# Performance work log

Hardware: AMD Instinct MI355X
Metric: run time of the kernel (lower is better)

## Reference

```python
"""One layer of a chunk-causal hybrid streaming-encoder trunk (Griffin-style parallel gated merge).

Inputs:
  x    (BATCH, SEQ, D_MODEL)        residual stream
  mem  (BATCH, MEM_TOKENS, D_MODEL) fixed memory tokens (shared by all layers)
  per-layer parameters, each with a leading DEPTH axis.
Output:
  (BATCH, SEQ, D_MODEL)

Layer:  h = RMSNorm(x)
        u = h @ w_in   (single combined projection, columns partitioned into
                        [rnn x | rnn gate | q | k | v | attn gate | mem q | mem gate | merge gates])
        A: causal depthwise conv(4) -> RG-LRU (associative scan), times SiLU gate
        B: chunked band attention (own chunk + 8 previous chunks), QK-norm,
           learned clipped relative-position bias, times SiLU gate
        M: cross-attention into RMSNorm(mem), QK-norm, times SiLU gate
        y = sum_b sigmoid(gate_b) * (branch_b @ w_proj_b);   x + y @ w_out
"""
import jax, jax.numpy as jnp
from jax import lax
import numpy as np

D_MODEL = 1024
BATCH = 16
SEQ = 4096
DEPTH = 1

CHUNK = 64
N_PAST_CHUNKS = 8
BAND_CHUNKS = N_PAST_CHUNKS + 1
D_RNN = 1024
RNN_BLOCKS = 8
RNN_BLOCK_DIM = D_RNN // RNN_BLOCKS
CONV_WIDTH = 4
LRU_C = 8.0
ATT_HEADS = 8
ATT_HEAD_DIM = 128
D_ATT = ATT_HEADS * ATT_HEAD_DIM
MAX_REL = 256
MEM_TOKENS = 256
MEM_HEADS = 4
MEM_HEAD_DIM = 256
D_MEM = MEM_HEADS * MEM_HEAD_DIM
N_BRANCHES = 3
D_IN = 2 * D_RNN + 4 * D_ATT + 2 * D_MEM + N_BRANCHES * D_MODEL
EPS = 1e-6
NEG_INF = -1e30


def _rmsnorm(x, g):
    xf = x.astype(jnp.float32)
    y = xf * lax.rsqrt(jnp.mean(xf * xf, axis=-1, keepdims=True) + EPS)
    return (y * g.astype(jnp.float32)).astype(x.dtype)


def _split_columns(u):
    sizes = (D_RNN, D_RNN, D_ATT, D_ATT, D_ATT, D_ATT, D_MEM, D_MEM, N_BRANCHES * D_MODEL)
    points = [int(p) for p in np.cumsum(sizes)[:-1]]
    return jnp.split(u, points, axis=-1)


def _rglru_branch(xr, conv_w, conv_b, wa, ba, wx, bx, lam):
    B, S, _ = xr.shape
    xc = lax.conv_general_dilated(
        xr, conv_w[:, None, :], window_strides=(1,), padding=[(CONV_WIDTH - 1, 0)],
        dimension_numbers=("NWC", "WIO", "NWC"), feature_group_count=D_RNN) + conv_b
    xb = xc.reshape(B, S, RNN_BLOCKS, RNN_BLOCK_DIM)
    r = jax.nn.sigmoid(jnp.einsum("bsni,nij->bsnj", xb, wa).reshape(B, S, D_RNN) + ba)
    i = jax.nn.sigmoid(jnp.einsum("bsni,nij->bsnj", xb, wx).reshape(B, S, D_RNN) + bx)
    log_a = -LRU_C * r.astype(jnp.float32) * jax.nn.softplus(-lam.astype(jnp.float32))
    a = jnp.exp(log_a)
    b = jnp.sqrt(-jnp.expm1(2.0 * log_a)) * (i * xc).astype(jnp.float32)

    def combine(left, right):
        a1, b1 = left
        a2, b2 = right
        return a1 * a2, a2 * b1 + b2

    _, h = lax.associative_scan(combine, (a, b), axis=1)
    return h.astype(xr.dtype)


def _chunk_band_attention(q, k, v, q_norm_g, k_norm_g, rel_bias):
    B, S, _ = q.shape
    n_chunks = S // CHUNK
    past = N_PAST_CHUNKS * CHUNK
    band = BAND_CHUNKS * CHUNK
    q = _rmsnorm(q.reshape(B, S, ATT_HEADS, ATT_HEAD_DIM), q_norm_g)
    k = _rmsnorm(k.reshape(B, S, ATT_HEADS, ATT_HEAD_DIM), k_norm_g)
    v = v.reshape(B, S, ATT_HEADS, ATT_HEAD_DIM)
    kp = jnp.pad(k, ((0, 0), (past, 0), (0, 0), (0, 0)))
    vp = jnp.pad(v, ((0, 0), (past, 0), (0, 0), (0, 0)))
    dist = jnp.arange(CHUNK)[:, None] + past - jnp.arange(band)[None, :]
    bias = rel_bias[:, jnp.clip(dist, -MAX_REL, MAX_REL) + MAX_REL].astype(jnp.float32)
    scale = ATT_HEAD_DIM ** -0.5

    def one_chunk(c):
        start = c * CHUNK
        qc = lax.dynamic_slice_in_dim(q, start, CHUNK, axis=1)
        kc = lax.dynamic_slice_in_dim(kp, start, band, axis=1)
        vc = lax.dynamic_slice_in_dim(vp, start, band, axis=1)
        s = jnp.einsum("bqhd,bkhd->bhqk", qc, kc).astype(jnp.float32) * scale + bias
        kpos = start - past + jnp.arange(band)
        s = jnp.where(kpos[None, None, None, :] >= 0, s, NEG_INF)
        p = jax.nn.softmax(s, axis=-1).astype(vc.dtype)
        return jnp.einsum("bhqk,bkhd->bqhd", p, vc)

    o = lax.map(one_chunk, jnp.arange(n_chunks))
    return o.transpose(1, 0, 2, 3, 4).reshape(B, S, D_ATT)


def _memory_attention(qm, mem_n, w_mem_kv, q_norm_g, k_norm_g):
    B, S, _ = qm.shape
    M = mem_n.shape[1]
    q = _rmsnorm(qm.reshape(B, S, MEM_HEADS, MEM_HEAD_DIM), q_norm_g)
    km, vm = jnp.split(mem_n @ w_mem_kv, 2, axis=-1)
    k = _rmsnorm(km.reshape(B, M, MEM_HEADS, MEM_HEAD_DIM), k_norm_g)
    v = vm.reshape(B, M, MEM_HEADS, MEM_HEAD_DIM)
    s = jnp.einsum("bshd,bmhd->bhsm", q, k).astype(jnp.float32) * (MEM_HEAD_DIM ** -0.5)
    p = jax.nn.softmax(s, axis=-1).astype(v.dtype)
    return jnp.einsum("bhsm,bmhd->bshd", p, v).reshape(B, S, D_MEM)


def _layer(x, mem, norm_g, mem_norm_g, w_in, b_merge, conv_w, conv_b, lru_wa, lru_ba,
           lru_wx, lru_bx, lru_lambda, q_norm_g, k_norm_g, rel_bias, w_mem_kv,
           mem_q_norm_g, mem_k_norm_g, w_proj_rnn, w_proj_att, w_proj_mem, w_out):
    B, S, _ = x.shape
    h = _rmsnorm(x, norm_g)
    xr, gr, q, k, v, ga, qm, gm, gmerge = _split_columns(h @ w_in)
    y_rnn = (_rglru_branch(xr, conv_w, conv_b, lru_wa, lru_ba, lru_wx, lru_bx, lru_lambda)
             * jax.nn.silu(gr)) @ w_proj_rnn
    y_att = (_chunk_band_attention(q, k, v, q_norm_g, k_norm_g, rel_bias)
             * jax.nn.silu(ga)) @ w_proj_att
    y_mem = (_memory_attention(qm, _rmsnorm(mem, mem_norm_g), w_mem_kv, mem_q_norm_g, mem_k_norm_g)
             * jax.nn.silu(gm)) @ w_proj_mem
    g = jax.nn.sigmoid(gmerge + b_merge).reshape(B, S, N_BRANCHES, D_MODEL)
    y = g[:, :, 0] * y_rnn + g[:, :, 1] * y_att + g[:, :, 2] * y_mem
    return x + y @ w_out


def setup_inputs(seed: int = 0) -> dict:
    key = jax.random.key(seed)
    ks = jax.random.split(key, 24)
    f32 = jnp.float32

    def nrm(k, shape, scale):
        return jax.random.normal(k, (DEPTH,) + shape, f32) * scale

    a8 = jax.random.uniform(ks[12], (DEPTH, D_RNN), f32, 0.9, 0.999)
    a = a8 ** (1.0 / LRU_C)
    lru_lambda = jnp.log(a) - jnp.log1p(-a)
    return {
        "x": jax.random.normal(ks[0], (BATCH, SEQ, D_MODEL), f32),
        "mem": jax.random.normal(ks[1], (BATCH, MEM_TOKENS, D_MODEL), f32),
        "norm_g": 1.0 + nrm(ks[2], (D_MODEL,), 0.05),
        "mem_norm_g": 1.0 + nrm(ks[3], (D_MODEL,), 0.05),
        "w_in": nrm(ks[4], (D_MODEL, D_IN), D_MODEL ** -0.5),
        "b_merge": nrm(ks[5], (N_BRANCHES * D_MODEL,), 0.01),
        "conv_w": nrm(ks[6], (CONV_WIDTH, D_RNN), CONV_WIDTH ** -0.5),
        "conv_b": nrm(ks[7], (D_RNN,), 0.01),
        "lru_wa": nrm(ks[8], (RNN_BLOCKS, RNN_BLOCK_DIM, RNN_BLOCK_DIM), RNN_BLOCK_DIM ** -0.5),
        "lru_ba": nrm(ks[9], (D_RNN,), 0.01),
        "lru_wx": nrm(ks[10], (RNN_BLOCKS, RNN_BLOCK_DIM, RNN_BLOCK_DIM), RNN_BLOCK_DIM ** -0.5),
        "lru_bx": nrm(ks[11], (D_RNN,), 0.01),
        "lru_lambda": lru_lambda,
        "q_norm_g": 1.0 + nrm(ks[13], (ATT_HEAD_DIM,), 0.05),
        "k_norm_g": 1.0 + nrm(ks[14], (ATT_HEAD_DIM,), 0.05),
        "rel_bias": nrm(ks[15], (ATT_HEADS, 2 * MAX_REL + 1), 0.1),
        "w_mem_kv": nrm(ks[16], (D_MODEL, 2 * D_MEM), D_MODEL ** -0.5),
        "mem_q_norm_g": 1.0 + nrm(ks[17], (MEM_HEAD_DIM,), 0.05),
        "mem_k_norm_g": 1.0 + nrm(ks[18], (MEM_HEAD_DIM,), 0.05),
        "w_proj_rnn": nrm(ks[19], (D_RNN, D_MODEL), D_RNN ** -0.5),
        "w_proj_att": nrm(ks[20], (D_ATT, D_MODEL), D_ATT ** -0.5),
        "w_proj_mem": nrm(ks[21], (D_MEM, D_MODEL), D_MEM ** -0.5),
        "w_out": nrm(ks[22], (D_MODEL, D_MODEL), D_MODEL ** -0.5),
    }


def reference(x, mem, norm_g, mem_norm_g, w_in, b_merge, conv_w, conv_b, lru_wa, lru_ba,
              lru_wx, lru_bx, lru_lambda, q_norm_g, k_norm_g, rel_bias, w_mem_kv,
              mem_q_norm_g, mem_k_norm_g, w_proj_rnn, w_proj_att, w_proj_mem, w_out):
    for l in range(DEPTH):
        x = _layer(x, mem, norm_g[l], mem_norm_g[l], w_in[l], b_merge[l], conv_w[l], conv_b[l],
                   lru_wa[l], lru_ba[l], lru_wx[l], lru_bx[l], lru_lambda[l], q_norm_g[l],
                   k_norm_g[l], rel_bias[l], w_mem_kv[l], mem_q_norm_g[l], mem_k_norm_g[l],
                   w_proj_rnn[l], w_proj_att[l], w_proj_mem[l], w_out[l])
    return x
```

## Files before the change

kernel.hip:

```cpp
#include <hip/hip_runtime.h>
#include <hip/hip_cooperative_groups.h>
#include <cstdio>
#include <cstddef>
namespace cg = cooperative_groups;

#define DI __device__ __forceinline__
typedef unsigned short u16;
using bf16x8 = __attribute__((ext_vector_type(8))) short;
using f32x4  = __attribute__((ext_vector_type(4))) float;
using f32x16 = __attribute__((ext_vector_type(16))) float;
using u32x4  = __attribute__((ext_vector_type(4))) unsigned;

constexpr int SEQ = 4096;
constexpr int GB = 4;
constexpr int NPASS = 4;
constexpr int TOK = GB * SEQ;
constexpr int SMEM_BYTES = 147456;
constexpr int T_TR = 2816 + 1024 + 512 + 64;
constexpr int T_ROWS = 8192 + 512;
constexpr float EPS = 1e-6f;

constexpr unsigned long long ACT = (unsigned long long)TOK * 1024 * 2;
constexpr unsigned long long OFF_wt_in = 0ull;
constexpr unsigned long long OFF_wt_prnn = OFF_wt_in + ((11264ull*1024*2 + 255ull) & ~255ull);
constexpr unsigned long long OFF_wt_patt = OFF_wt_prnn + ((1024ull*1024*2 + 255ull) & ~255ull);
constexpr unsigned long long OFF_wt_pmem = OFF_wt_patt + ((1024ull*1024*2 + 255ull) & ~255ull);
constexpr unsigned long long OFF_wt_out = OFF_wt_pmem + ((1024ull*1024*2 + 255ull) & ~255ull);
constexpr unsigned long long OFF_wt_memkv = OFF_wt_out + ((1024ull*1024*2 + 255ull) & ~255ull);
constexpr unsigned long long OFF_wt_a = OFF_wt_memkv + ((2048ull*1024*2 + 255ull) & ~255ull);
constexpr unsigned long long OFF_wt_x = OFF_wt_a + ((8ull*128*128*2 + 255ull) & ~255ull);
constexpr unsigned long long OFF_h = OFF_wt_x + ((8ull*128*128*2 + 255ull) & ~255ull);
constexpr unsigned long long OFF_mem_n = OFF_h + ((65536ull*1024*2 + 255ull) & ~255ull);
constexpr unsigned long long OFF_memk = OFF_mem_n + ((4096ull*1024*2 + 255ull) & ~255ull);
constexpr unsigned long long OFF_memvt = OFF_memk + ((4096ull*1024*2 + 255ull) & ~255ull);
constexpr unsigned long long OFF_xr = OFF_memvt + ((4096ull*1024*2 + 255ull) & ~255ull);
constexpr unsigned long long OFF_grs = OFF_xr + ((ACT + 255ull) & ~255ull);
constexpr unsigned long long OFF_qn = OFF_grs + ((ACT + 255ull) & ~255ull);
constexpr unsigned long long OFF_kn = OFF_qn + ((ACT + 255ull) & ~255ull);
constexpr unsigned long long OFF_vt = OFF_kn + ((ACT + 255ull) & ~255ull);
constexpr unsigned long long OFF_gas = OFF_vt + ((ACT + 255ull) & ~255ull);
constexpr unsigned long long OFF_qm = OFF_gas + ((ACT + 255ull) & ~255ull);
constexpr unsigned long long OFF_gms = OFF_qm + ((ACT + 255ull) & ~255ull);
constexpr unsigned long long OFF_gsig = OFF_gms + ((ACT + 255ull) & ~255ull);
constexpr unsigned long long OFF_hloc = OFF_gsig + ((ACT*3 + 255ull) & ~255ull);
constexpr unsigned long long OFF_cuma = OFF_hloc + ((ACT*2 + 255ull) & ~255ull);
constexpr unsigned long long OFF_chA = OFF_cuma + ((ACT*2 + 255ull) & ~255ull);
constexpr unsigned long long OFF_chH = OFF_chA + (((unsigned long long)GB*64*1024*4 + 255ull) & ~255ull);
constexpr unsigned long long OFF_rnn_g = OFF_chH + (((unsigned long long)GB*64*1024*4 + 255ull) & ~255ull);
constexpr unsigned long long OFF_att_g = OFF_rnn_g + ((ACT + 255ull) & ~255ull);
constexpr unsigned long long OFF_mem_g = OFF_att_g + ((ACT + 255ull) & ~255ull);
constexpr unsigned long long OFF_y = OFF_mem_g + ((ACT + 255ull) & ~255ull);
constexpr unsigned long long OFF_bar = OFF_y + ((ACT + 255ull) & ~255ull);
constexpr unsigned long long WS_NEED = OFF_bar + 256ull;
DI unsigned char* oq(unsigned char* w) { asm volatile("" : "+s"(w)); return w; }
struct Params {
  const float *x, *mem, *norm_g, *mem_norm_g, *w_in, *b_merge, *conv_w, *conv_b, *lru_wa, *lru_ba, *lru_wx, *lru_bx,
      *lru_lambda, *q_norm_g, *k_norm_g, *rel_bias, *w_mem_kv, *mem_q_norm_g, *mem_k_norm_g, *w_proj_rnn, *w_proj_att,
      *w_proj_mem, *w_out;
  float* out;
  unsigned char* ws;
  int step_lo, step_hi;
  DI u16* wt_in() const { return (u16*)(ws + OFF_wt_in); }
  DI u16* wt_prnn() const { return (u16*)(ws + OFF_wt_prnn); }
  DI u16* wt_patt() const { return (u16*)(ws + OFF_wt_patt); }
  DI u16* wt_pmem() const { return (u16*)(ws + OFF_wt_pmem); }
  DI u16* wt_out() const { return (u16*)(ws + OFF_wt_out); }
  DI u16* wt_memkv() const { return (u16*)(ws + OFF_wt_memkv); }
  DI u16* wt_a() const { return (u16*)(ws + OFF_wt_a); }
  DI u16* wt_x() const { return (u16*)(ws + OFF_wt_x); }
  DI u16* h() const { return (u16*)(ws + OFF_h); }
  DI u16* mem_n() const { return (u16*)(ws + OFF_mem_n); }
  DI u16* memk() const { return (u16*)(ws + OFF_memk); }
  DI u16* memvt() const { return (u16*)(ws + OFF_memvt); }
  DI u16* xr() const { return (u16*)(ws + OFF_xr); }
  DI u16* grs() const { return (u16*)(ws + OFF_grs); }
  DI u16* qn() const { return (u16*)(ws + OFF_qn); }
  DI u16* kn() const { return (u16*)(ws + OFF_kn); }
  DI u16* vt() const { return (u16*)(ws + OFF_vt); }
  DI u16* gas() const { return (u16*)(ws + OFF_gas); }
  DI u16* qm() const { return (u16*)(ws + OFF_qm); }
  DI u16* gms() const { return (u16*)(ws + OFF_gms); }
  DI u16* gsig() const { return (u16*)(ws + OFF_gsig); }
  DI u16* hloc() const { return (u16*)(ws + OFF_hloc); }
  DI u16* ytmp() const { return (u16*)(ws + OFF_hloc); }
  DI u16* cuma() const { return (u16*)(ws + OFF_cuma); }
  DI float* chA() const { return (float*)(ws + OFF_chA); }
  DI float* chH() const { return (float*)(ws + OFF_chH); }
  DI u16* rnn_g() const { return (u16*)(ws + OFF_rnn_g); }
  DI u16* att_g() const { return (u16*)(ws + OFF_att_g); }
  DI u16* mem_g() const { return (u16*)(ws + OFF_mem_g); }
  DI u16* y() const { return (u16*)(ws + OFF_y); }
};

DI void fast_barrier(unsigned* ctr, unsigned target) {
  asm volatile("s_waitcnt vmcnt(0)" ::: "memory");
  __syncthreads();
  if (__builtin_amdgcn_workitem_id_x() == 0) {
    __builtin_amdgcn_fence(__ATOMIC_RELEASE, "agent");
    asm volatile("s_waitcnt vmcnt(0)" ::: "memory");
    (void)__hip_atomic_fetch_add(ctr, 1u, __ATOMIC_RELAXED, __HIP_MEMORY_SCOPE_AGENT);
    unsigned sp = 0;
    while (__hip_atomic_load(ctr, __ATOMIC_RELAXED, __HIP_MEMORY_SCOPE_AGENT) < target) {
      __builtin_amdgcn_s_sleep(1);
      if (++sp > (1u << 24)) break;
    }
    __builtin_amdgcn_fence(__ATOMIC_ACQUIRE, "agent");
    asm volatile("s_waitcnt vmcnt(0)" ::: "memory");
  }
  __syncthreads();
}
DI int get_tid() { int t = __builtin_amdgcn_workitem_id_x(); asm volatile("" : "+v"(t)); return t; }
typedef float f32x2_t __attribute__((ext_vector_type(2)));
typedef __bf16 bf16x2_t __attribute__((ext_vector_type(2)));
DI unsigned pack2(float a, float b) { f32x2_t v = {a, b}; return __builtin_bit_cast(unsigned, __builtin_convertvector(v, bf16x2_t)); }
DI u16 f2bf(float x) { return (u16)(pack2(x, x) & 0xffffu); }
DI float bf2f(u16 b) { return __uint_as_float(((unsigned)b) << 16); }
DI float sigm(float v) { return __builtin_amdgcn_rcpf(1.f + __builtin_amdgcn_exp2f(-1.4426950408889634f * v)); }
DI float silu(float v) { return v * sigm(v); }
DI uint4 pack8(const float* v) { uint4 r; r.x = pack2(v[0], v[1]); r.y = pack2(v[2], v[3]); r.z = pack2(v[4], v[5]); r.w = pack2(v[6], v[7]); return r; }
DI void unpack8(uint4 r, float* v) {
  v[0] = __uint_as_float(r.x << 16); v[1] = __uint_as_float(r.x & 0xffff0000u);
  v[2] = __uint_as_float(r.y << 16); v[3] = __uint_as_float(r.y & 0xffff0000u);
  v[4] = __uint_as_float(r.z << 16); v[5] = __uint_as_float(r.z & 0xffff0000u);
  v[6] = __uint_as_float(r.w << 16); v[7] = __uint_as_float(r.w & 0xffff0000u);
}

template <bool PANEL>
DI void transpose_tile(const float* __restrict__ src, int R, int C, u16* __restrict__ dst, int tr, int tc, float* tile) {
  const int tid = get_tid();
  __syncthreads();
#pragma unroll
  for (int i = 0; i < 2; ++i) {
    const int r = (tid >> 4) + 32 * i, c4 = (tid & 15) * 4;
    const float4 v = *(const float4*)(src + (size_t)(tr * 64 + r) * C + tc * 64 + c4);
    tile[r * 65 + c4 + 0] = v.x; tile[r * 65 + c4 + 1] = v.y; tile[r * 65 + c4 + 2] = v.z; tile[r * 65 + c4 + 3] = v.w;
  }
  __syncthreads();
  {
    const int c = tid >> 3, r8 = (tid & 7) * 8;
    float v[8];
#pragma unroll
    for (int j = 0; j < 8; ++j) v[j] = tile[(r8 + j) * 65 + c];
    if (PANEL) *(uint4*)(dst + ((size_t)tr * C + tc * 64 + c) * 64 + r8) = pack8(v);
    else *(uint4*)(dst + (size_t)(tc * 64 + c) * R + tr * 64 + r8) = pack8(v);
  }
}

DI void rms_row(const float* __restrict__ src, const float* __restrict__ g, u16* __restrict__ dst, size_t ROWS, size_t r) {
  const int lane = get_tid() & 63;
  float4 v[4];
  float ss = 0.f;
#pragma unroll
  for (int i = 0; i < 4; ++i) {
    v[i] = *(const float4*)(src + i * 256 + lane * 4);
    ss += v[i].x * v[i].x + v[i].y * v[i].y + v[i].z * v[i].z + v[i].w * v[i].w;
  }
#pragma unroll
  for (int o = 32; o >= 1; o >>= 1) ss += __shfl_xor(ss, o);
  const float rstd = rsqrtf(ss * (1.f / 1024.f) + EPS);
#pragma unroll
  for (int i = 0; i < 4; ++i) {
    const float4 gg = *(const float4*)(g + i * 256 + lane * 4);
    uint2 o;
    o.x = pack2(v[i].x * rstd * gg.x, v[i].y * rstd * gg.y);
    o.y = pack2(v[i].z * rstd * gg.z, v[i].w * rstd * gg.w);
    *(uint2*)(dst + ((size_t)(i * 4 + (lane >> 4)) * ROWS + r) * 64 + (lane & 15) * 4) = o;
  }
}

DI void step_prep(const Params& p, unsigned char* smem) {
  float* tile = (float*)smem;
  for (int it = blockIdx.x; it < T_TR + T_ROWS; it += gridDim.x) {
    if (it < T_TR) {
      int j = it;
      if (j < 2816) { transpose_tile<true>(p.w_in, 1024, 11264, p.wt_in(), j % 16, j / 16, tile); continue; }
      j -= 2816;
      if (j < 1024) {
        const int k = j >> 8, jj = j & 255;
        const float* s = k == 0 ? p.w_proj_rnn : k == 1 ? p.w_proj_att : k == 2 ? p.w_proj_mem : p.w_out;
        u16* d = k == 0 ? p.wt_prnn() : k == 1 ? p.wt_patt() : k == 2 ? p.wt_pmem() : p.wt_out();
        transpose_tile<true>(s, 1024, 1024, d, jj % 16, jj / 16, tile);
        continue;
      }
      j -= 1024;
      if (j < 512) { transpose_tile<true>(p.w_mem_kv, 1024, 2048, p.wt_memkv(), j % 16, j / 16, tile); continue; }
      j -= 512;
      {
        const int mat = j >> 5, jj = j & 31, n = jj >> 2, tr = (jj >> 1) & 1, tc = jj & 1;
        transpose_tile<false>((mat ? p.lru_wx : p.lru_wa) + n * 16384, 128, 128, (mat ? p.wt_x() : p.wt_a()) + n * 16384, tr, tc, tile);
      }
    } else {
      const int r = (it - T_TR) * 8 + (get_tid() >> 6);
      if (r < 65536) rms_row(p.x + (size_t)r * 1024, p.norm_g, p.h(), 65536, r);
      else { const int m = r - 65536; rms_row(p.mem + (size_t)m * 1024, p.mem_norm_g, p.mem_n(), 4096, m); }
    }
  }
}

DI void zero_acc(f32x16 (&acc)[2][4]) {
#pragma unroll
  for (int a = 0; a < 2; ++a)
#pragma unroll
    for (int b = 0; b < 4; ++b)
#pragma unroll
      for (int r = 0; r < 16; ++r) acc[a][b][r] = 0.f;
}

DI void gemm_kloop(const u16* __restrict__ A, size_t aks, const u16* __restrict__ Bt, size_t bks, int K, f32x16 (&acc)[2][4],
                   unsigned char* smem) {
  u16* sA = (u16*)smem;
  const int tid = get_tid(), lane = tid & 63, wave = tid >> 6, wm = wave >> 1, wn = wave & 1;
  const int lr = tid >> 3, lc = (tid & 7) * 8;
  const u16* ga = A + (size_t)lr * 64 + lc;
  const u16* gb = Bt + (size_t)lr * 64 + lc;
  constexpr size_t sa64 = 4096, sb64 = 4096;
  u32x4 ra0 = *(const u32x4*)(ga), ra1 = *(const u32x4*)(ga + sa64), ra2 = *(const u32x4*)(ga + 2 * sa64), ra3 = *(const u32x4*)(ga + 3 * sa64);
  u32x4 rb0 = *(const u32x4*)(gb), rb1 = *(const u32x4*)(gb + sb64), rb2 = *(const u32x4*)(gb + 2 * sb64), rb3 = *(const u32x4*)(gb + 3 * sb64);
  const int nk = K >> 6;
  const int pa_off = (wm * 64 + (lane & 31)) * 72 + (lane >> 5) * 8;
  const int pb_off = 18432 + (wn * 128 + (lane & 31)) * 72 + (lane >> 5) * 8;
  const int wa_off = lr * 72 + lc;
  const int wb_off = 18432 + lr * 72 + lc;
  __syncthreads();
  {
    u16* d = sA + wa_off;
    *(u32x4*)(d) = ra0; *(u32x4*)(d + 64 * 72) = ra1; *(u32x4*)(d + 128 * 72) = ra2; *(u32x4*)(d + 192 * 72) = ra3;
    d = sA + wb_off;
    *(u32x4*)(d) = rb0; *(u32x4*)(d + 64 * 72) = rb1; *(u32x4*)(d + 128 * 72) = rb2; *(u32x4*)(d + 192 * 72) = rb3;
  }
  if (nk > 1) {
    ga += aks; gb += bks;
    ra0 = *(const u32x4*)(ga); ra1 = *(const u32x4*)(ga + sa64); ra2 = *(const u32x4*)(ga + 2 * sa64); ra3 = *(const u32x4*)(ga + 3 * sa64);
    rb0 = *(const u32x4*)(gb); rb1 = *(const u32x4*)(gb + sb64); rb2 = *(const u32x4*)(gb + 2 * sb64); rb3 = *(const u32x4*)(gb + 3 * sb64);
  }
  __syncthreads();
  for (int kt = 0; kt < nk; ++kt) {
    const int cur = (kt & 1) * 36864, nxt = 36864 - cur;
    const bool wr = kt + 1 < nk, ld = kt + 2 < nk;
    if (ld) { ga += aks; gb += bks; }
    const u16* pa = sA + cur + pa_off;
    const u16* pb = sA + cur + pb_off;
    u16* da = sA + nxt + wa_off;
    u16* db = sA + nxt + wb_off;
#pragma unroll
    for (int s = 0; s < 4; ++s) {
      if (wr) {
        if (s == 0) { *(u32x4*)(da) = ra0; *(u32x4*)(da + 64 * 72) = ra1; }
        if (s == 1) { *(u32x4*)(da + 128 * 72) = ra2; *(u32x4*)(da + 192 * 72) = ra3; }
        if (s == 2) { *(u32x4*)(db) = rb0; *(u32x4*)(db + 64 * 72) = rb1; }
        if (s == 3) { *(u32x4*)(db + 128 * 72) = rb2; *(u32x4*)(db + 192 * 72) = rb3; }
      }
      if (ld) {
        if (s == 0) { ra0 = *(const u32x4*)(ga); ra1 = *(const u32x4*)(ga + sa64); }
        if (s == 1) { ra2 = *(const u32x4*)(ga + 2 * sa64); ra3 = *(const u32x4*)(ga + 3 * sa64); }
        if (s == 2) { rb0 = *(const u32x4*)(gb); rb1 = *(const u32x4*)(gb + sb64); }
        if (s == 3) { rb2 = *(const u32x4*)(gb + 2 * sb64); rb3 = *(const u32x4*)(gb + 3 * sb64); }
      }
      const bf16x8 a0 = *(const bf16x8*)(pa + s * 16);
      const bf16x8 a1 = *(const bf16x8*)(pa + 32 * 72 + s * 16);
      const bf16x8 b0 = *(const bf16x8*)(pb + s * 16);
      const bf16x8 b1 = *(const bf16x8*)(pb + 32 * 72 + s * 16);
      const bf16x8 b2 = *(const bf16x8*)(pb + 64 * 72 + s * 16);
      const bf16x8 b3 = *(const bf16x8*)(pb + 96 * 72 + s * 16);
      acc[0][0] = __builtin_amdgcn_mfma_f32_32x32x16_bf16(a0, b0, acc[0][0], 0, 0, 0);
      acc[0][1] = __builtin_amdgcn_mfma_f32_32x32x16_bf16(a0, b1, acc[0][1], 0, 0, 0);
      acc[0][2] = __builtin_amdgcn_mfma_f32_32x32x16_bf16(a0, b2, acc[0][2], 0, 0, 0);
      acc[0][3] = __builtin_amdgcn_mfma_f32_32x32x16_bf16(a0, b3, acc[0][3], 0, 0, 0);
      acc[1][0] = __builtin_amdgcn_mfma_f32_32x32x16_bf16(a1, b0, acc[1][0], 0, 0, 0);
      acc[1][1] = __builtin_amdgcn_mfma_f32_32x32x16_bf16(a1, b1, acc[1][1], 0, 0, 0);
      acc[1][2] = __builtin_amdgcn_mfma_f32_32x32x16_bf16(a1, b2, acc[1][2], 0, 0, 0);
      acc[1][3] = __builtin_amdgcn_mfma_f32_32x32x16_bf16(a1, b3, acc[1][3], 0, 0, 0);
      __builtin_amdgcn_sched_barrier(0);
    }
    __syncthreads();
  }
}

template <typename F>
DI void wave_epilogue(const f32x16 (&acc)[2][4], unsigned char* smem, F f) {
  const int tid = get_tid(), lane = tid & 63, wave = tid >> 6;
  float* sW = (float*)smem + wave * (32 * 132);
#pragma unroll
  for (int mi = 0; mi < 2; ++mi) {
#pragma unroll
    for (int ni = 0; ni < 4; ++ni)
#pragma unroll
      for (int r = 0; r < 16; ++r) {
        const int row = (r & 3) + 8 * (r >> 2) + 4 * (lane >> 5);
        sW[row * 132 + ni * 32 + (lane & 31)] = acc[mi][ni][r];
      }
    __builtin_amdgcn_fence(__ATOMIC_RELEASE, "wavefront");
    __builtin_amdgcn_fence(__ATOMIC_ACQUIRE, "wavefront");
    f(mi, sW);
    __builtin_amdgcn_fence(__ATOMIC_RELEASE, "wavefront");
    __builtin_amdgcn_fence(__ATOMIC_ACQUIRE, "wavefront");
  }
}

template <typename F>
DI void slab_rows(const float* sW, F f) {
  const int lane = get_tid() & 63, rsub = lane >> 3, chunk = lane & 7;
#pragma unroll
  for (int i = 0; i < 4; ++i)
#pragma unroll
    for (int hf = 0; hf < 2; ++hf) {
      const int row = i * 8 + rsub, c = hf * 64 + chunk * 8;
      float v[8];
      const float4 a = *(const float4*)(sW + row * 132 + c), b = *(const float4*)(sW + row * 132 + c + 4);
      v[0] = a.x; v[1] = a.y; v[2] = a.z; v[3] = a.w; v[4] = b.x; v[5] = b.y; v[6] = b.z; v[7] = b.w;
      f(row, c, v, i);
    }
}

DI void slab_store_transposed(const float* sW, u16* __restrict__ dst, size_t ldd) {
  const int lane = get_tid() & 63;
#pragma unroll
  for (int dd = 0; dd < 2; ++dd)
#pragma unroll
    for (int j = 0; j < 4; ++j) {
      const int d = lane + 64 * dd;
      float v[8];
#pragma unroll
      for (int e = 0; e < 8; ++e) v[e] = sW[(j * 8 + e) * 132 + d];
      *(uint4*)(dst + (size_t)d * ldd + j * 8) = pack8(v);
    }
}

DI void step_memkv(const Params& p, unsigned char* smem) {
  for (int t = blockIdx.x; t < 16 * 8; t += gridDim.x) {
    const int mt = t % 16, nt = t / 16;
    f32x16 acc[2][4];
    zero_acc(acc);
    gemm_kloop(p.mem_n() + (size_t)mt * 256 * 64, (size_t)4096 * 64, p.wt_memkv() + (size_t)nt * 256 * 64, (size_t)2048 * 64, 1024, acc, smem);
    const int wave = get_tid() >> 6, wm = wave >> 1, wn = wave & 1;
    wave_epilogue(acc, smem, [&](int mi, const float* sW) {
      const int r0 = wm * 64 + mi * 32;
      if (nt < 4) {
        u16* dst = p.memk() + ((size_t)mt * 256 + r0) * 1024 + nt * 256 + wn * 128;
        slab_rows(sW, [&](int row, int c, const float* v, int i_) { *(uint4*)(dst + (size_t)row * 1024 + c) = pack8(v); });
      } else {
        const int hh = nt - 4;
        slab_store_transposed(sW, p.memvt() + ((size_t)(mt * 4 + hh) * 256 + wn * 128) * 256 + r0, 256);
      }
    });
  }
}

DI void memk_norm_row(const Params& p, int row) {
  const int lane = get_tid() & 63;
  u16* ptr = p.memk() + (size_t)row * 1024 + lane * 16;
  float v[16];
  unpack8(*(const uint4*)ptr, v);
  unpack8(*(const uint4*)(ptr + 8), v + 8);
  float ss = 0.f;
#pragma unroll
  for (int e = 0; e < 16; ++e) ss += v[e] * v[e];
#pragma unroll
  for (int o = 1; o <= 8; o <<= 1) ss += __shfl_xor(ss, o);
  const float sc = rsqrtf(ss * (1.f / 256.f) + EPS);
  const float* g = p.mem_k_norm_g + (lane & 15) * 16;
#pragma unroll
  for (int e = 0; e < 16; ++e) v[e] *= sc * g[e];
  *(uint4*)ptr = pack8(v);
  *(uint4*)(ptr + 8) = pack8(v + 8);
}

DI void step_gemm1(const Params& p, int pass, bool first, unsigned char* smem) {
  if (pass == 0 && first) {
    for (int it = blockIdx.x; it < 512; it += gridDim.x) memk_norm_row(p, it * 8 + (get_tid() >> 6));
  }
  const u16* A = p.h() + (size_t)pass * TOK * 64;
  constexpr int MT = TOK / 256;
  for (int t = blockIdx.x; t < MT * 44; t += gridDim.x) {
    const int mt = t % MT, nt = t / MT;
    f32x16 acc[2][4];
    zero_acc(acc);
    gemm_kloop(A + (size_t)mt * 256 * 64, (size_t)65536 * 64, p.wt_in() + (size_t)nt * 256 * 64, (size_t)11264 * 64, 1024, acc, smem);
    const int wave = get_tid() >> 6, wm = wave >> 1, wn = wave & 1;
    const int seg = nt >> 2, cb = (nt & 3) * 256 + wn * 128;
    wave_epilogue(acc, smem, [&](int mi, const float* sW) {
      const size_t rowbase = (size_t)mt * 256 + wm * 64 + mi * 32;
      if (seg == 0 || seg == 6) {
        u16* dst = (seg == 0 ? p.xr() : p.qm()) + rowbase * 1024 + cb;
        slab_rows(sW, [&](int row, int c, const float* v, int i_) { *(uint4*)(dst + (size_t)row * 1024 + c) = pack8(v); });
      } else if (seg == 1 || seg == 5 || seg == 7) {
        u16* dst = (seg == 1 ? p.grs() : seg == 5 ? p.gas() : p.gms()) + rowbase * 1024 + cb;
        slab_rows(sW, [&](int row, int c, const float* v, int i_) {
          float o[8];
#pragma unroll
          for (int e = 0; e < 8; ++e) o[e] = silu(v[e]);
          *(uint4*)(dst + (size_t)row * 1024 + c) = pack8(o);
        });
      } else if (seg == 2 || seg == 3) {
        float ss[4] = {0.f, 0.f, 0.f, 0.f};
        slab_rows(sW, [&](int row, int c, const float* v, int i_) {
#pragma unroll
          for (int e = 0; e < 8; ++e) ss[i_] += v[e] * v[e];
        });
        float sc[4];
#pragma unroll
        for (int q_ = 0; q_ < 4; ++q_) {
          float t_ = ss[q_];
          t_ += __shfl_xor(t_, 1); t_ += __shfl_xor(t_, 2); t_ += __shfl_xor(t_, 4);
          sc[q_] = rsqrtf(t_ * (1.f / 128.f) + EPS) * (seg == 2 ? 0.08838834764831845f * 1.4426950408889634f : 1.f);
        }
        const float* g = seg == 2 ? p.q_norm_g : p.k_norm_g;
        u16* dst = (seg == 2 ? p.qn() : p.kn()) + rowbase * 1024 + cb;
        slab_rows(sW, [&](int row, int c, const float* v, int i_) {
          float o[8];
          const float4 g0 = *(const float4*)(g + c), g1 = *(const float4*)(g + c + 4);
          const float s_ = sc[i_];
          o[0] = v[0] * s_ * g0.x; o[1] = v[1] * s_ * g0.y; o[2] = v[2] * s_ * g0.z; o[3] = v[3] * s_ * g0.w;
          o[4] = v[4] * s_ * g1.x; o[5] = v[5] * s_ * g1.y; o[6] = v[6] * s_ * g1.z; o[7] = v[7] * s_ * g1.w;
          *(uint4*)(dst + (size_t)row * 1024 + c) = pack8(o);
        });
      } else if (seg == 4) {
        const int bl = mt >> 4, s0 = (mt & 15) * 256 + wm * 64 + mi * 32, hh = cb >> 7;
        slab_store_transposed(sW, p.vt() + (size_t)(bl * 8 + hh) * 128 * 4096 + s0, 4096);
      } else {
        const int gc = (nt - 32) * 256 + wn * 128;
        const float* bm = p.b_merge + gc;
        u16* dst = p.gsig() + rowbase * 3072 + gc;
        slab_rows(sW, [&](int row, int c, const float* v, int i_) {
          float o[8];
          const float4 b0 = *(const float4*)(bm + c), b1 = *(const float4*)(bm + c + 4);
          o[0] = sigm(v[0] + b0.x); o[1] = sigm(v[1] + b0.y); o[2] = sigm(v[2] + b0.z); o[3] = sigm(v[3] + b0.w);
          o[4] = sigm(v[4] + b1.x); o[5] = sigm(v[5] + b1.y); o[6] = sigm(v[6] + b1.z); o[7] = sigm(v[7] + b1.w);
          *(uint4*)(dst + (size_t)row * 3072 + c) = pack8(o);
        });
      }
    });
  }
}

template <int HD, bool BAND>
DI void attn_core(const u16* __restrict__ Q, const u16* __restrict__ K, const u16* __restrict__ Vt, int ldv, int u0, int u1,
                  const float* __restrict__ bias_row, const float* __restrict__ qg,
                  u16* __restrict__ Out, size_t orow0, int okb, const u16* __restrict__ Gate, unsigned char* smem) {
  constexpr int KS = HD / 32, DB = HD / 16, LDK = HD + 8, NCH = HD / 64;
  u16* sK = (u16*)smem;
  u16* sV = (u16*)(smem + 64 * LDK * 2);
  float* sBias = (float*)(smem + 64 * LDK * 2 + HD * 72 * 2);
  const int tid = get_tid(), lane = tid & 63, w = tid >> 6, l15 = lane & 15, g = lane >> 4, sb = w >> 2, wq = w & 3;
  __syncthreads();
  if (BAND) { for (int i = tid; i < 513; i += 512) sBias[i] = bias_row[i] * 1.4426950408889634f; }
  const float bias_far = BAND ? bias_row[512] * 1.4426950408889634f : 0.f;
  bf16x8 qf[KS];
  {
    const u16* qrow = Q + (size_t)(w * 16 + l15) * 1024 + g * 8;
#pragma unroll
    for (int ks = 0; ks < KS; ++ks) qf[ks] = *(const bf16x8*)(qrow + ks * 32);
    if (!BAND) {
      float ss = 0.f;
#pragma unroll
      for (int ks = 0; ks < KS; ++ks) {
        float v[8];
        unpack8(__builtin_bit_cast(uint4, qf[ks]), v);
#pragma unroll
        for (int e = 0; e < 8; ++e) ss += v[e] * v[e];
      }
      ss += __shfl_xor(ss, 16);
      ss += __shfl_xor(ss, 32);
      const float sc = rsqrtf(ss * (1.f / HD) + EPS) * (0.0625f * 1.4426950408889634f);
#pragma unroll
      for (int ks = 0; ks < KS; ++ks) {
        float v[8];
        unpack8(__builtin_bit_cast(uint4, qf[ks]), v);
        const float4 g0 = *(const float4*)(qg + ks * 32 + g * 8), g1 = *(const float4*)(qg + ks * 32 + g * 8 + 4);
        v[0] *= sc * g0.x; v[1] *= sc * g0.y; v[2] *= sc * g0.z; v[3] *= sc * g0.w;
        v[4] *= sc * g1.x; v[5] *= sc * g1.y; v[6] *= sc * g1.z; v[7] *= sc * g1.w;
        qf[ks] = __builtin_bit_cast(bf16x8, pack8(v));
      }
    }
  }
  f32x4 o[DB];
#pragma unroll
  for (int db = 0; db < DB; ++db) o[db] = f32x4{0.f, 0.f, 0.f, 0.f};
  float m = -1e30f, lsum = 0.f;

  const int krow = tid >> 3, kpart = (tid & 7) * (HD / 8);
  u32x4 rkA[NCH], rvA[NCH], rkB[HD == 128 ? NCH : 1], rvB[HD == 128 ? NCH : 1];
  auto load_tile = [&](int u, auto& rk, auto& rv) {
    const u16* ksrc = K + ((size_t)u * 64 + krow) * 1024 + kpart;
#pragma unroll
    for (int i = 0; i < NCH; ++i) rk[i] = *(const u32x4*)(ksrc + i * 8);
#pragma unroll
    for (int i = 0; i < NCH; ++i) {
      const int id = tid + 512 * i, d = id >> 3, cc = id & 7;
      rv[i] = *(const u32x4*)(Vt + (size_t)d * ldv + u * 64 + cc * 8);
    }
  };
  auto store_tile = [&](const auto& rk, const auto& rv) {
#pragma unroll
    for (int i = 0; i < NCH; ++i) *(u32x4*)(sK + krow * LDK + kpart + i * 8) = rk[i];
#pragma unroll
    for (int i = 0; i < NCH; ++i) {
      const int id = tid + 512 * i, d = id >> 3, cc = id & 7;
      *(u32x4*)(sV + d * 72 + cc * 8) = rv[i];
    }
  };
  auto compute_tile = [&](int u) {
    if (BAND && (u < sb || u > sb + 8)) return;
    f32x4 s[4];
#pragma unroll
    for (int kb = 0; kb < 4; ++kb) {
      s[kb] = f32x4{0.f, 0.f, 0.f, 0.f};
#pragma unroll
      for (int ks = 0; ks < KS; ++ks) {
        const bf16x8 kf = *(const bf16x8*)(sK + (kb * 16 + l15) * LDK + ks * 32 + g * 8);
        s[kb] = __builtin_amdgcn_mfma_f32_16x16x32_bf16(kf, qf[ks], s[kb], 0, 0, 0);
      }
      if (HD > 128) __builtin_amdgcn_sched_barrier(0);
    }
    float mx = -1e30f;
    if (BAND) {
      if ((8 + sb - u) * 64 - 63 >= 256) {
#pragma unroll
        for (int kb = 0; kb < 4; ++kb)
#pragma unroll
          for (int i = 0; i < 4; ++i) s[kb][i] += bias_far;
      } else {
        const int dbase = (8 + sb - u) * 64 + (wq * 16 + l15) - g * 4 + 256;
#pragma unroll
        for (int kb = 0; kb < 4; ++kb)
#pragma unroll
          for (int i = 0; i < 4; ++i) s[kb][i] += sBias[min(dbase - (kb * 16 + i), 512)];
      }
    }
#pragma unroll
    for (int kb = 0; kb < 4; ++kb)
#pragma unroll
      for (int i = 0; i < 4; ++i) mx = fmaxf(mx, s[kb][i]);
    mx = fmaxf(mx, __shfl_xor(mx, 16));
    mx = fmaxf(mx, __shfl_xor(mx, 32));
    const float mn = fmaxf(m, mx);
    const float alpha = __builtin_amdgcn_exp2f(m - mn);
    m = mn;
    lsum *= alpha;
#pragma unroll
    for (int db = 0; db < DB; ++db) { o[db][0] *= alpha; o[db][1] *= alpha; o[db][2] *= alpha; o[db][3] *= alpha; }
    bf16x8 pf[2];
#pragma unroll
    for (int k2 = 0; k2 < 2; ++k2) {
      float pv[8];
#pragma unroll
      for (int i = 0; i < 4; ++i) {
        pv[i] = __builtin_amdgcn_exp2f(s[2 * k2][i] - mn);
        pv[4 + i] = __builtin_amdgcn_exp2f(s[2 * k2 + 1][i] - mn);
      }
#pragma unroll
      for (int e = 0; e < 8; ++e) lsum += pv[e];
      pf[k2] = __builtin_bit_cast(bf16x8, pack8(pv));
    }
#pragma unroll
    for (int db = 0; db < DB; ++db) {
#pragma unroll
      for (int k2 = 0; k2 < 2; ++k2) {
        const u16* vp = sV + (db * 16 + l15) * 72 + k2 * 32 + g * 4;
        const uint2 lo = *(const uint2*)vp, hi = *(const uint2*)(vp + 16);
        uint4 vv; vv.x = lo.x; vv.y = lo.y; vv.z = hi.x; vv.w = hi.y;
        o[db] = __builtin_amdgcn_mfma_f32_16x16x32_bf16(__builtin_bit_cast(bf16x8, vv), pf[k2], o[db], 0, 0, 0);
      }
      if (HD > 128 && (db & 3) == 3) __builtin_amdgcn_sched_barrier(0);
    }
  };
  load_tile(u0, rkA, rvA);
  if (HD == 128) {
    if (u0 + 1 < u1) load_tile(u0 + 1, rkB, rvB);
    for (int u = u0; u < u1; u += 2) {
      __syncthreads();
      store_tile(rkA, rvA);
      __syncthreads();
      if (u + 2 < u1) load_tile(u + 2, rkA, rvA);
      compute_tile(u);
      if (u + 1 < u1) {
        __syncthreads();
        store_tile(rkB, rvB);
        __syncthreads();
        if (u + 3 < u1) load_tile(u + 3, rkB, rvB);
        compute_tile(u + 1);
      }
    }
  } else {
    for (int u = u0; u < u1; ++u) {
      __syncthreads();
      store_tile(rkA, rvA);
      __syncthreads();
      if (u + 1 < u1) load_tile(u + 1, rkA, rvA);
      compute_tile(u);
    }
  }
  lsum += __shfl_xor(lsum, 16);
  lsum += __shfl_xor(lsum, 32);
  const float inv = 1.f / lsum;
  {
    const size_t ro = (size_t)(w * 16 + l15) * 1024 + g * 4;
#pragma unroll
    for (int db = 0; db < DB; ++db) {
      const uint2 gv = *(const uint2*)(Gate + ro + db * 16);
      uint2 ov;
      ov.x = pack2(o[db][0] * inv * __uint_as_float(gv.x << 16), o[db][1] * inv * __uint_as_float(gv.x & 0xffff0000u));
      ov.y = pack2(o[db][2] * inv * __uint_as_float(gv.y << 16), o[db][3] * inv * __uint_as_float(gv.y & 0xffff0000u));
      *(uint2*)(Out + ((size_t)((okb >> 6) + (db >> 2)) * TOK + orow0 + w * 16 + l15) * 64 + (db & 3) * 16 + g * 4) = ov;
    }
  }
}

DI void rnn_local_item(const Params& p, int bl, int c0, int n, unsigned char* smem) {
  const int tid = get_tid(), sbk = tid >> 8, tl = tid & 255, lane = tid & 63, w = tl >> 6, l15 = lane & 15, g = lane >> 4;
  unsigned char* sm = smem + sbk * 67584;
  float* sxc = (float*)sm;
  float* sa = (float*)(sm + 33792);
  u16* sxcb = (u16*)(sm + 33792);
  const int c = c0 + sbk;
  const int ch0 = n * 128;
  const size_t tok0 = (size_t)bl * 4096 + c * 64;
  __syncthreads();
  {
    const int c8 = (tl & 15) * 8, t4 = (tl >> 4) * 4;
    const u16* src = p.xr() + tok0 * 1024 + ch0 + c8;
    uint4 xr_[7];
#pragma unroll
    for (int j = 0; j < 7; ++j) {
      const int t = t4 - 3 + j;
      if (c * 64 + t >= 0) xr_[j] = *(const uint4*)(src + (ptrdiff_t)t * 1024);
      else xr_[j] = uint4{0u, 0u, 0u, 0u};
    }
    float wv[4][8], cbv[8];
#pragma unroll
    for (int k = 0; k < 4; ++k) {
      const float4 w0 = *(const float4*)(p.conv_w + k * 1024 + ch0 + c8), w1 = *(const float4*)(p.conv_w + k * 1024 + ch0 + c8 + 4);
      wv[k][0] = w0.x; wv[k][1] = w0.y; wv[k][2] = w0.z; wv[k][3] = w0.w; wv[k][4] = w1.x; wv[k][5] = w1.y; wv[k][6] = w1.z; wv[k][7] = w1.w;
    }
    {
      const float4 b0 = *(const float4*)(p.conv_b + ch0 + c8), b1 = *(const float4*)(p.conv_b + ch0 + c8 + 4);
      cbv[0] = b0.x; cbv[1] = b0.y; cbv[2] = b0.z; cbv[3] = b0.w; cbv[4] = b1.x; cbv[5] = b1.y; cbv[6] = b1.z; cbv[7] = b1.w;
    }
    float xf[7][8];
#pragma unroll
    for (int j = 0; j < 7; ++j) unpack8(xr_[j], xf[j]);
#pragma unroll
    for (int tt = 0; tt < 4; ++tt) {
      float xc[8];
#pragma unroll
      for (int e = 0; e < 8; ++e)
        xc[e] = wv[0][e] * xf[tt][e] + wv[1][e] * xf[tt + 1][e] + wv[2][e] * xf[tt + 2][e] + wv[3][e] * xf[tt + 3][e] + cbv[e];
      float* d = sxc + (t4 + tt) * 132 + c8;
      *(float4*)d = float4{xc[0], xc[1], xc[2], xc[3]};
      *(float4*)(d + 4) = float4{xc[4], xc[5], xc[6], xc[7]};
      *(uint4*)(sxcb + (t4 + tt) * 136 + c8) = pack8(xc);
    }
  }
  __syncthreads();
  f32x4 accR[4][2], accI[4][2];
#pragma unroll
  for (int tb = 0; tb < 4; ++tb)
#pragma unroll
    for (int jb = 0; jb < 2; ++jb) { accR[tb][jb] = f32x4{0.f, 0.f, 0.f, 0.f}; accI[tb][jb] = f32x4{0.f, 0.f, 0.f, 0.f}; }
  {
    bf16x8 bR[2][4], bI[2][4];
#pragma unroll
    for (int jb = 0; jb < 2; ++jb)
#pragma unroll
      for (int ks = 0; ks < 4; ++ks) {
        const size_t off = (size_t)n * 16384 + (size_t)(32 * w + jb * 16 + l15) * 128 + ks * 32 + g * 8;
        bR[jb][ks] = *(const bf16x8*)(p.wt_a() + off);
        bI[jb][ks] = *(const bf16x8*)(p.wt_x() + off);
      }
#pragma unroll
    for (int tb = 0; tb < 4; ++tb)
#pragma unroll
      for (int ks = 0; ks < 4; ++ks) {
        const bf16x8 af = *(const bf16x8*)(sxcb + (tb * 16 + l15) * 136 + ks * 32 + g * 8);
#pragma unroll
        for (int jb = 0; jb < 2; ++jb) {
          accR[tb][jb] = __builtin_amdgcn_mfma_f32_16x16x32_bf16(af, bR[jb][ks], accR[tb][jb], 0, 0, 0);
          accI[tb][jb] = __builtin_amdgcn_mfma_f32_16x16x32_bf16(af, bI[jb][ks], accI[tb][jb], 0, 0, 0);
        }
      }
  }
  __syncthreads();
#pragma unroll
  for (int jb = 0; jb < 2; ++jb) {
    const int ch = 32 * w + jb * 16 + l15;
    const float ba = p.lru_ba[ch0 + ch], bx = p.lru_bx[ch0 + ch];
    const float sp = log1pf(expf(-p.lru_lambda[ch0 + ch]));
#pragma unroll
    for (int tb = 0; tb < 4; ++tb)
#pragma unroll
      for (int r = 0; r < 4; ++r) {
        const int t = tb * 16 + g * 4 + r;
        const float rg = sigm(accR[tb][jb][r] + ba), ig = sigm(accI[tb][jb][r] + bx);
        const float la = -8.f * rg * sp;
        const float a = __expf(la);
        const float mult = __builtin_amdgcn_sqrtf(fmaxf(1.f - __expf(2.f * la), 0.f));
        const float xc = sxc[t * 132 + ch];
        sa[t * 132 + ch] = a;
        sxc[t * 132 + ch] = mult * (ig * xc);
      }
  }
  __syncthreads();
  {
    const int ch = tl & 127, half = tl >> 7, tb = half * 32;
    float hh = 0.f, A = 1.f;
#pragma unroll 8
    for (int t = tb; t < tb + 32; ++t) {
      const float a = sa[t * 132 + ch];
      hh = a * hh + sxc[t * 132 + ch];
      A *= a;
      sxc[t * 132 + ch] = hh;
      sa[t * 132 + ch] = A;
    }
    __syncthreads();
  }
  {
    const int c8 = (tl & 15) * 8, r0 = tl >> 4;
    float cH[8], cA[8];
    {
      const float4 h0 = *(const float4*)(sxc + 31 * 132 + c8), h1 = *(const float4*)(sxc + 31 * 132 + c8 + 4);
      const float4 a0 = *(const float4*)(sa + 31 * 132 + c8), a1 = *(const float4*)(sa + 31 * 132 + c8 + 4);
      cH[0] = h0.x; cH[1] = h0.y; cH[2] = h0.z; cH[3] = h0.w; cH[4] = h1.x; cH[5] = h1.y; cH[6] = h1.z; cH[7] = h1.w;
      cA[0] = a0.x; cA[1] = a0.y; cA[2] = a0.z; cA[3] = a0.w; cA[4] = a1.x; cA[5] = a1.y; cA[6] = a1.z; cA[7] = a1.w;
    }
#pragma unroll
    for (int i = 0; i < 4; ++i) {
      const int row = r0 + 16 * i;
      const float4 h0 = *(const float4*)(sxc + row * 132 + c8), h1 = *(const float4*)(sxc + row * 132 + c8 + 4);
      const float4 a0 = *(const float4*)(sa + row * 132 + c8), a1 = *(const float4*)(sa + row * 132 + c8 + 4);
      float hv[8] = {h0.x, h0.y, h0.z, h0.w, h1.x, h1.y, h1.z, h1.w};
      float av[8] = {a0.x, a0.y, a0.z, a0.w, a1.x, a1.y, a1.z, a1.w};
      if (i >= 2) {
#pragma unroll
        for (int e = 0; e < 8; ++e) { hv[e] += av[e] * cH[e]; av[e] *= cA[e]; }
      }
      const size_t o = (tok0 + row) * 1024 + ch0 + c8;
      *(uint4*)(p.hloc() + o) = pack8(hv);
      *(uint4*)(p.cuma() + o) = pack8(av);
      if (row == 63) {
        float* da = p.chA() + ((size_t)bl * 64 + c) * 1024 + ch0 + c8;
        float* dh = p.chH() + ((size_t)bl * 64 + c) * 1024 + ch0 + c8;
        *(float4*)da = float4{av[0], av[1], av[2], av[3]}; *(float4*)(da + 4) = float4{av[4], av[5], av[6], av[7]};
        *(float4*)dh = float4{hv[0], hv[1], hv[2], hv[3]}; *(float4*)(dh + 4) = float4{hv[4], hv[5], hv[6], hv[7]};
      }
    }
  }
}

DI void step_mix(const Params& p, int pass, unsigned char* smem) {
  constexpr int NB = GB * 32 * 8, NM = GB * 32 * 4, NR = GB * 32 * 8;
  for (int it = blockIdx.x; it < NB + NM + NR; it += gridDim.x) {
    if (it < NM) {
      const int hh = it & 3, tt = (it >> 2) & 31, bl = it >> 7;
      const int bgl = pass * GB + bl;
      const size_t tok = (size_t)bl * 4096 + tt * 128;
      attn_core<256, false>(p.qm() + tok * 1024 + hh * 256, p.memk() + (size_t)bgl * 256 * 1024 + hh * 256,
                            p.memvt() + (size_t)(bgl * 4 + hh) * 256 * 256, 256, 0, 4, nullptr, p.mem_q_norm_g,
                            p.mem_g(), tok, hh * 256, p.gms() + tok * 1024 + hh * 256, smem);
    } else if (it < NM + NB) {
      const int idx = it - NM;
      const int hh = idx & 7, cc = (idx >> 3) & 31, bl = idx >> 8;
      const int c0 = 2 * ((cc + 8 * bl) & 31);
      const size_t tok = (size_t)bl * 4096 + c0 * 64;
      const int u0 = c0 >= 8 ? 0 : 8 - c0;
      const u16* K0 = p.kn() + ((ptrdiff_t)bl * 4096 + (ptrdiff_t)(c0 - 8) * 64) * 1024 + hh * 128;
      const u16* V0 = p.vt() + (size_t)(bl * 8 + hh) * 128 * 4096 + (ptrdiff_t)(c0 - 8) * 64;
      attn_core<128, true>(p.qn() + tok * 1024 + hh * 128, K0, V0, 4096, u0, 10, p.rel_bias + hh * 513, nullptr,
                           p.att_g(), tok, hh * 128, p.gas() + tok * 1024 + hh * 128, smem);
    } else {
      const int idx = it - NM - NB;
      const int n = idx & 7, cp = (idx >> 3) & 31, bl = idx >> 8;
      rnn_local_item(p, bl, 2 * cp, n, smem);
    }
  }
}

DI void step_rnnfin(const Params& p, unsigned char* smem) {
  constexpr int NR = GB * 64 * 8;
  float* sP = (float*)smem;
  const int tid = get_tid(), ch = tid & 127, q = tid >> 7;
  for (int it = blockIdx.x; it < NR; it += gridDim.x) {
    const int n = it & 7, c = (it >> 3) & 63, bl = it >> 9;
    const int ch0 = n * 128;
    float Aq = 1.f, Hq = 0.f;
    {
      const float* pa = p.chA() + ((size_t)bl * 64) * 1024 + ch0 + ch;
      const float* ph = p.chH() + ((size_t)bl * 64) * 1024 + ch0 + ch;
      float av[16], hv[16];
#pragma unroll
      for (int j = 0; j < 16; ++j) {
        const int k = q * 16 + j;
        const int kk = k < c ? k : 0;
        av[j] = pa[(size_t)kk * 1024];
        hv[j] = ph[(size_t)kk * 1024];
        if (k >= c) { av[j] = 1.f; hv[j] = 0.f; }
      }
#pragma unroll
      for (int j = 0; j < 16; ++j) { Hq = Hq * av[j] + hv[j]; Aq *= av[j]; }
    }
    __syncthreads();
    sP[(q * 2 + 0) * 128 + ch] = Aq;
    sP[(q * 2 + 1) * 128 + ch] = Hq;
    __syncthreads();
    if (tid < 128) {
      float carry = 0.f;
#pragma unroll
      for (int qq = 0; qq < 4; ++qq) carry = carry * sP[(qq * 2 + 0) * 128 + ch] + sP[(qq * 2 + 1) * 128 + ch];
      sP[1024 + ch] = carry;
    }
    __syncthreads();
    {
      const int c8 = (tid & 15) * 8;
      float cr[8];
      {
        const float4 c0 = *(const float4*)(sP + 1024 + c8), c1 = *(const float4*)(sP + 1024 + c8 + 4);
        cr[0] = c0.x; cr[1] = c0.y; cr[2] = c0.z; cr[3] = c0.w; cr[4] = c1.x; cr[5] = c1.y; cr[6] = c1.z; cr[7] = c1.w;
      }
#pragma unroll
      for (int i = 0; i < 2; ++i) {
        const int row = (tid >> 4) + 32 * i;
        const size_t tokr = (size_t)bl * 4096 + c * 64 + row;
        const size_t o = tokr * 1024 + ch0 + c8;
        float hl[8], cu[8], gr[8], ov[8];
        unpack8(*(const uint4*)(p.hloc() + o), hl);
        unpack8(*(const uint4*)(p.cuma() + o), cu);
        unpack8(*(const uint4*)(p.grs() + o), gr);
#pragma unroll
        for (int e = 0; e < 8; ++e) ov[e] = (hl[e] + cu[e] * cr[e]) * gr[e];
        *(uint4*)(p.rnn_g() + ((size_t)((ch0 + c8) >> 6) * TOK + tokr) * 64 + ((ch0 + c8) & 63)) = pack8(ov);
      }
    }
  }
}

DI void step_proj(const Params& p, unsigned char* smem) {
  constexpr int MT = TOK / 256;
  u16* ytmp = p.ytmp();
  for (int t = blockIdx.x; t < MT * 4; t += gridDim.x) {
    const int mt = t % MT, nt = t / MT;
    const int wave = get_tid() >> 6, wm = wave >> 1, wn = wave & 1;
#pragma unroll 1
    for (int b = 0; b < 3; ++b) {
      const u16* A = (b == 0 ? p.rnn_g() : b == 1 ? p.att_g() : p.mem_g()) + (size_t)mt * 256 * 64;
      const u16* W = (b == 0 ? p.wt_prnn() : b == 1 ? p.wt_patt() : p.wt_pmem()) + (size_t)nt * 256 * 64;
      f32x16 acc[2][4];
      zero_acc(acc);
      gemm_kloop(A, (size_t)TOK * 64, W, (size_t)1024 * 64, 1024, acc, smem);
      wave_epilogue(acc, smem, [&](int mi, const float* sW) {
        const size_t rowbase = (size_t)mt * 256 + wm * 64 + mi * 32;
        const int cb = nt * 256 + wn * 128;
        const u16* gs = p.gsig() + rowbase * 3072 + b * 1024 + cb;
        u16* yt = ytmp + ((size_t)(t * 8 + wave) * 2 + mi) * 4096 + (get_tid() & 63) * 8;
        u16* yo = p.y();
        slab_rows(sW, [&](int row, int c, const float* v, int i_) {
          float gv[8], o[8];
          unpack8(*(const uint4*)(gs + (size_t)row * 3072 + c), gv);
          u16* yp = yt + (i_ * 2 + (c >> 6)) * 512;
          if (b == 0) {
#pragma unroll
            for (int e = 0; e < 8; ++e) o[e] = v[e] * gv[e];
          } else {
            float yv_[8];
            unpack8(*(const uint4*)yp, yv_);
#pragma unroll
            for (int e = 0; e < 8; ++e) o[e] = yv_[e] + v[e] * gv[e];
          }
          if (b < 2) {
            *(uint4*)yp = pack8(o);
          } else {
            *(uint4*)(yo + ((size_t)((cb + c) >> 6) * TOK + rowbase + row) * 64 + ((cb + c) & 63)) = pack8(o);
          }
        });
      });
    }
  }
}

DI void step_out(const Params& p, int pass, unsigned char* smem) {
  constexpr int MT = TOK / 256;
  for (int t = blockIdx.x; t < MT * 4; t += gridDim.x) {
    const int mt = t % MT, nt = t / MT;
    f32x16 acc[2][4];
    zero_acc(acc);
    gemm_kloop(p.y() + (size_t)mt * 256 * 64, (size_t)TOK * 64, p.wt_out() + (size_t)nt * 256 * 64, (size_t)1024 * 64, 1024, acc, smem);
    const int wave = get_tid() >> 6, wm = wave >> 1, wn = wave & 1;
    wave_epilogue(acc, smem, [&](int mi, const float* sW) {
      const size_t gbase = ((size_t)pass * TOK + (size_t)mt * 256 + wm * 64 + mi * 32) * 1024 + nt * 256 + wn * 128;
      const float* xs = p.x + gbase;
      float* dst = p.out + gbase;
      slab_rows(sW, [&](int row, int c, const float* v, int i_) {
        const float4 x0 = *(const float4*)(xs + (size_t)row * 1024 + c), x1 = *(const float4*)(xs + (size_t)row * 1024 + c + 4);
        float4 o0, o1;
        o0.x = x0.x + v[0]; o0.y = x0.y + v[1]; o0.z = x0.z + v[2]; o0.w = x0.w + v[3];
        o1.x = x1.x + v[4]; o1.y = x1.y + v[5]; o1.z = x1.z + v[6]; o1.w = x1.w + v[7];
        *(float4*)(dst + (size_t)row * 1024 + c) = o0;
        *(float4*)(dst + (size_t)row * 1024 + c + 4) = o1;
      });
    });
  }
}

DI void run_phase(const Params& p, int pass, int ph, bool first, unsigned char* smem) {
  if (ph == 0) step_gemm1(p, pass, first, smem);
  else if (ph == 1) step_mix(p, pass, smem);
  else if (ph == 2) step_rnnfin(p, smem);
  else if (ph == 3) step_proj(p, smem);
  else step_out(p, pass, smem);
}

__global__ void __launch_bounds__(512) mega_kernel(Params p_in) {
  __shared__ __attribute__((aligned(16))) unsigned char smem[SMEM_BYTES];
  cg::grid_group grid = cg::this_grid();
  const Params& p = p_in;
  unsigned* bar = (unsigned*)(p.ws + OFF_bar);
  unsigned nbar = 0;
  for (int step = p.step_lo; step < p.step_hi; ++step) {
    if (step == 0) step_prep(p, smem);
    else if (step == 1) step_memkv(p, smem);
    else {
      const int pass = (step - 2) / 5, ph = (step - 2) % 5;
#ifdef DUP_PH
      if (ph == DUP_PH) { run_phase(p, pass, ph, true, smem); ++nbar; fast_barrier(bar, nbar * gridDim.x); run_phase(p, pass, ph, false, smem); }
      else
#endif
      run_phase(p, pass, ph, true, smem);
    }
    if (step + 1 < p.step_hi) {
      if (p.step_hi < 0) grid.sync();
      if (step >= 2 && (step - 2) % 5 == 4) {   }
      else { ++nbar; fast_barrier(bar, nbar * gridDim.x); }
    }
  }
}

extern "C" void kernel_launch(void* const* d_in, const int* in_sizes, int n_in, void* d_out, int out_size, void* d_ws,
                              size_t ws_size, hipStream_t stream) {
  static int grid_blocks = 0;
  if (!grid_blocks) {
    int dev = 0, cus = 0, per_cu = 0;
    (void)hipGetDevice(&dev);
    (void)hipDeviceGetAttribute(&cus, hipDeviceAttributeMultiprocessorCount, dev);
    (void)hipOccupancyMaxActiveBlocksPerMultiprocessor(&per_cu, mega_kernel, 512, 0);
    if (per_cu > 1) per_cu = 1;
    if (per_cu < 1) per_cu = 1;
    grid_blocks = cus * per_cu;
  }
  Params p{};
  const float* const* in = (const float* const*)d_in;
  p.x = in[0]; p.mem = in[1]; p.norm_g = in[2]; p.mem_norm_g = in[3]; p.w_in = in[4]; p.b_merge = in[5]; p.conv_w = in[6];
  p.conv_b = in[7]; p.lru_wa = in[8]; p.lru_ba = in[9]; p.lru_wx = in[10]; p.lru_bx = in[11]; p.lru_lambda = in[12];
  p.q_norm_g = in[13]; p.k_norm_g = in[14]; p.rel_bias = in[15]; p.w_mem_kv = in[16]; p.mem_q_norm_g = in[17];
  p.mem_k_norm_g = in[18]; p.w_proj_rnn = in[19]; p.w_proj_att = in[20]; p.w_proj_mem = in[21]; p.w_out = in[22];
  p.out = (float*)d_out;
  p.ws = (unsigned char*)d_ws;
  if (WS_NEED > ws_size) { fprintf(stderr, "workspace too small: need %llu have %zu\n", WS_NEED, ws_size); return; }
  p.step_lo = 0; p.step_hi = 2 + 5 * NPASS;
  (void)hipMemsetAsync((unsigned char*)d_ws + OFF_bar, 0, 256, stream);
  void* args[] = {&p};
  hipError_t e = hipLaunchCooperativeKernel((void*)mega_kernel, dim3(grid_blocks), dim3(512), args, 0, stream);
  if (e != hipSuccess) fprintf(stderr, "cooperative launch failed: %s (grid %d)\n", hipGetErrorString(e), grid_blocks);
}
```

Measured before the change: 4.194 ms.

## Add hierarchical XCD barrier, new band-attention core, RNN split and epilogue prefetch

```diff
diff --git a/kernel.hip b/kernel.hip
--- a/kernel.hip
+++ b/kernel.hip
@@ -51,7 +51,7 @@
 constexpr unsigned long long OFF_mem_g = OFF_att_g + ((ACT + 255ull) & ~255ull);
 constexpr unsigned long long OFF_y = OFF_mem_g + ((ACT + 255ull) & ~255ull);
 constexpr unsigned long long OFF_bar = OFF_y + ((ACT + 255ull) & ~255ull);
-constexpr unsigned long long WS_NEED = OFF_bar + 256ull;
+constexpr unsigned long long WS_NEED = OFF_bar + 4096ull;
 DI unsigned char* oq(unsigned char* w) { asm volatile("" : "+s"(w)); return w; }
 struct Params {
   const float *x, *mem, *norm_g, *mem_norm_g, *w_in, *b_merge, *conv_w, *conv_b, *lru_wa, *lru_ba, *lru_wx, *lru_bx,
@@ -92,20 +92,51 @@
   DI u16* y() const { return (u16*)(ws + OFF_y); }
 };
 
-DI void fast_barrier(unsigned* ctr, unsigned target) {
+#define XB_XCNT(j) (32 * (1 + (j)))
+#define XB_XSUB(j) (32 * (9 + (j)))
+#define XB_XGEN(j) (32 * (17 + (j)))
+#define XB_TOP (32 * 25)
+#define XB_TOPGEN (32 * 26)
+DI unsigned xb_ld(unsigned* p) { return __hip_atomic_load(p, __ATOMIC_RELAXED, __HIP_MEMORY_SCOPE_AGENT); }
+DI unsigned xb_add(unsigned* p, unsigned v) { return __hip_atomic_fetch_add(p, v, __ATOMIC_RELAXED, __HIP_MEMORY_SCOPE_AGENT); }
+DI void xcd_barrier(unsigned* bar, unsigned xcc, volatile unsigned* st) {
   asm volatile("s_waitcnt vmcnt(0)" ::: "memory");
   __syncthreads();
   if (__builtin_amdgcn_workitem_id_x() == 0) {
-    __builtin_amdgcn_fence(__ATOMIC_RELEASE, "agent");
-    asm volatile("s_waitcnt vmcnt(0)" ::: "memory");
-    (void)__hip_atomic_fetch_add(ctr, 1u, __ATOMIC_RELAXED, __HIP_MEMORY_SCOPE_AGENT);
-    unsigned sp = 0;
-    while (__hip_atomic_load(ctr, __ATOMIC_RELAXED, __HIP_MEMORY_SCOPE_AGENT) < target) {
-      __builtin_amdgcn_s_sleep(1);
-      if (++sp > (1u << 24)) break;
-    }
-    __builtin_amdgcn_fence(__ATOMIC_ACQUIRE, "agent");
-    asm volatile("s_waitcnt vmcnt(0)" ::: "memory");
+    unsigned nloc = st[0], nx = st[1];
+    if (nloc == 0u) {
+      const unsigned G = gridDim.x;
+      unsigned sp = 0;
+      for (;;) {
+        unsigned sum = 0, cnt = 0, mine = 0;
+        for (unsigned j = 0; j < 8; ++j) { const unsigned c = xb_ld(bar + XB_XCNT(j)); sum += c; cnt += c > 0u ? 1u : 0u; mine = j == xcc ? c : mine; }
+        nloc = mine; nx = cnt;
+        if (sum == G) break;
+        __builtin_amdgcn_s_sleep(1);
+        if (++sp > (1u << 22)) break;
+      }
+      if (nloc == 0u) nloc = 1u;
+      if (nx == 0u) nx = 1u;
+      st[0] = nloc; st[1] = nx;
+    }
+    const unsigned old = xb_add(bar + XB_XSUB(xcc), 1u);
+    const unsigned gen = old / nloc;
+    if (old + 1u == (gen + 1u) * nloc) {
+      __builtin_amdgcn_fence(__ATOMIC_RELEASE, "agent");
+      asm volatile("s_waitcnt vmcnt(0)" ::: "memory");
+      const unsigned og = xb_add(bar + XB_TOP, 1u);
+      const unsigned tg = og / nx;
+      if (og + 1u == (tg + 1u) * nx) (void)xb_add(bar + XB_TOPGEN, 1u);
+      else { unsigned sp = 0; while (xb_ld(bar + XB_TOPGEN) == tg) { __builtin_amdgcn_s_sleep(1); if (++sp > (1u << 24)) break; } }
+      __builtin_amdgcn_fence(__ATOMIC_ACQUIRE, "agent");
+      (void)xb_add(bar + XB_XGEN(xcc), 1u);
+      asm volatile("s_waitcnt vmcnt(0)" ::: "memory");
+    } else {
+      unsigned sp = 0;
+      while (xb_ld(bar + XB_XGEN(xcc)) == gen) { __builtin_amdgcn_s_sleep(1); if (++sp > (1u << 24)) break; }
+      __builtin_amdgcn_fence(__ATOMIC_ACQUIRE, "agent");
+      asm volatile("s_waitcnt vmcnt(0)" ::: "memory");
+    }
   }
   __syncthreads();
 }
@@ -297,6 +328,28 @@
   }
 }
 
+template <typename P, typename F>
+DI void wave_epilogue_pre(const f32x16 (&acc)[2][4], unsigned char* smem, P pre, F f) {
+  const int tid = get_tid(), lane = tid & 63, wave = tid >> 6;
+  float* sW = (float*)smem + wave * (32 * 132);
+#pragma unroll
+  for (int mi = 0; mi < 2; ++mi) {
+    pre(mi);
+#pragma unroll
+    for (int ni = 0; ni < 4; ++ni)
+#pragma unroll
+      for (int r = 0; r < 16; ++r) {
+        const int row = (r & 3) + 8 * (r >> 2) + 4 * (lane >> 5);
+        sW[row * 132 + ni * 32 + (lane & 31)] = acc[mi][ni][r];
+      }
+    __builtin_amdgcn_fence(__ATOMIC_RELEASE, "wavefront");
+    __builtin_amdgcn_fence(__ATOMIC_ACQUIRE, "wavefront");
+    f(mi, sW);
+    __builtin_amdgcn_fence(__ATOMIC_RELEASE, "wavefront");
+    __builtin_amdgcn_fence(__ATOMIC_ACQUIRE, "wavefront");
+  }
+}
+
 template <typename F>
 DI void slab_rows(const float* sW, F f) {
   const int lane = get_tid() & 63, rsub = lane >> 3, chunk = lane & 7;
@@ -405,10 +458,12 @@
           sc[q_] = rsqrtf(t_ * (1.f / 128.f) + EPS) * (seg == 2 ? 0.08838834764831845f * 1.4426950408889634f : 1.f);
         }
         const float* g = seg == 2 ? p.q_norm_g : p.k_norm_g;
+        float4 gq_[2][2];
+        { const int ch_ = (get_tid() & 7) * 8; gq_[0][0] = *(const float4*)(g + ch_); gq_[0][1] = *(const float4*)(g + ch_ + 4); gq_[1][0] = *(const float4*)(g + 64 + ch_); gq_[1][1] = *(const float4*)(g + 64 + ch_ + 4); }
         u16* dst = (seg == 2 ? p.qn() : p.kn()) + rowbase * 1024 + cb;
         slab_rows(sW, [&](int row, int c, const float* v, int i_) {
           float o[8];
-          const float4 g0 = *(const float4*)(g + c), g1 = *(const float4*)(g + c + 4);
+          const float4 g0 = gq_[c >> 6][0], g1 = gq_[c >> 6][1];
           const float s_ = sc[i_];
           o[0] = v[0] * s_ * g0.x; o[1] = v[1] * s_ * g0.y; o[2] = v[2] * s_ * g0.z; o[3] = v[3] * s_ * g0.w;
           o[4] = v[4] * s_ * g1.x; o[5] = v[5] * s_ * g1.y; o[6] = v[6] * s_ * g1.z; o[7] = v[7] * s_ * g1.w;
@@ -420,10 +475,12 @@
       } else {
         const int gc = (nt - 32) * 256 + wn * 128;
         const float* bm = p.b_merge + gc;
+        float4 bq_[2][2];
+        { const int ch_ = (get_tid() & 7) * 8; bq_[0][0] = *(const float4*)(bm + ch_); bq_[0][1] = *(const float4*)(bm + ch_ + 4); bq_[1][0] = *(const float4*)(bm + 64 + ch_); bq_[1][1] = *(const float4*)(bm + 64 + ch_ + 4); }
         u16* dst = p.gsig() + rowbase * 3072 + gc;
         slab_rows(sW, [&](int row, int c, const float* v, int i_) {
           float o[8];
-          const float4 b0 = *(const float4*)(bm + c), b1 = *(const float4*)(bm + c + 4);
+          const float4 b0 = bq_[c >> 6][0], b1 = bq_[c >> 6][1];
           o[0] = sigm(v[0] + b0.x); o[1] = sigm(v[1] + b0.y); o[2] = sigm(v[2] + b0.z); o[3] = sigm(v[3] + b0.w);
           o[4] = sigm(v[4] + b1.x); o[5] = sigm(v[5] + b1.y); o[6] = sigm(v[6] + b1.z); o[7] = sigm(v[7] + b1.w);
           *(uint4*)(dst + (size_t)row * 3072 + c) = pack8(o);
@@ -595,9 +652,12 @@
   const float inv = 1.f / lsum;
   {
     const size_t ro = (size_t)(w * 16 + l15) * 1024 + g * 4;
+    uint2 gall[DB];
+#pragma unroll
+    for (int db = 0; db < DB; ++db) gall[db] = *(const uint2*)(Gate + ro + db * 16);
 #pragma unroll
     for (int db = 0; db < DB; ++db) {
-      const uint2 gv = *(const uint2*)(Gate + ro + db * 16);
+      const uint2 gv = gall[db];
       uint2 ov;
       ov.x = pack2(o[db][0] * inv * __uint_as_float(gv.x << 16), o[db][1] * inv * __uint_as_float(gv.x & 0xffff0000u));
       ov.y = pack2(o[db][2] * inv * __uint_as_float(gv.y << 16), o[db][3] * inv * __uint_as_float(gv.y & 0xffff0000u));
@@ -606,7 +666,159 @@
   }
 }
 
-DI void rnn_local_item(const Params& p, int bl, int c0, int n, unsigned char* smem) {
+DI void band_core(const u16* __restrict__ Q, const u16* __restrict__ K, const u16* __restrict__ Vt, int u0,
+                  const float* __restrict__ bias_row, u16* __restrict__ Out, size_t orow0, int okb, const u16* __restrict__ Gate,
+                  unsigned char* smem) {
+  constexpr int HD = 128, KS = 4, DB = 8, LDK = HD + 8, NCH = 2, U1 = 12;
+  u16* sK = (u16*)smem;
+  u16* sV = (u16*)(smem + 64 * LDK * 2);
+  float* sBias = (float*)(smem + 64 * LDK * 2 + HD * 72 * 2);
+  const int tid = get_tid(), lane = tid & 63, w = tid >> 6, l15 = lane & 15, g = lane >> 4, sbq = w >> 1, wh = w & 1;
+  __syncthreads();
+  for (int i = tid; i < 513; i += 512) sBias[i] = bias_row[i] * 1.4426950408889634f;
+  const float bias_far = bias_row[512] * 1.4426950408889634f;
+  bf16x8 qf[2][KS];
+#pragma unroll
+  for (int qb = 0; qb < 2; ++qb) {
+    const u16* qrow = Q + (size_t)(w * 32 + qb * 16 + l15) * 1024 + g * 8;
+#pragma unroll
+    for (int ks = 0; ks < KS; ++ks) qf[qb][ks] = *(const bf16x8*)(qrow + ks * 32);
+  }
+  f32x4 o[2][DB];
+#pragma unroll
+  for (int qb = 0; qb < 2; ++qb)
+#pragma unroll
+    for (int db = 0; db < DB; ++db) o[qb][db] = f32x4{0.f, 0.f, 0.f, 0.f};
+  float m[2] = {-1e30f, -1e30f}, lsum[2] = {0.f, 0.f};
+
+  const int krow = tid >> 3, kpart = (tid & 7) * (HD / 8);
+  u32x4 rkA[NCH], rvA[NCH], rkB[NCH], rvB[NCH];
+  auto load_tile = [&](int u, u32x4 (&rk)[NCH], u32x4 (&rv)[NCH]) {
+    const u16* ksrc = K + ((size_t)u * 64 + krow) * 1024 + kpart;
+#pragma unroll
+    for (int i = 0; i < NCH; ++i) rk[i] = *(const u32x4*)(ksrc + i * 8);
+#pragma unroll
+    for (int i = 0; i < NCH; ++i) {
+      const int id = tid + 512 * i, d = id >> 3, cc = id & 7;
+      rv[i] = *(const u32x4*)(Vt + (size_t)d * 4096 + u * 64 + cc * 8);
+    }
+  };
+  auto store_tile = [&](const u32x4 (&rk)[NCH], const u32x4 (&rv)[NCH]) {
+#pragma unroll
+    for (int i = 0; i < NCH; ++i) *(u32x4*)(sK + krow * LDK + kpart + i * 8) = rk[i];
+#pragma unroll
+    for (int i = 0; i < NCH; ++i) {
+      const int id = tid + 512 * i, d = id >> 3, cc = id & 7;
+      *(u32x4*)(sV + d * 72 + cc * 8) = rv[i];
+    }
+  };
+  auto compute_tile = [&](int u) {
+    if (u < sbq || u > sbq + 8) return;
+    f32x4 s[2][4];
+#pragma unroll
+    for (int kb = 0; kb < 4; ++kb) {
+      s[0][kb] = f32x4{0.f, 0.f, 0.f, 0.f};
+      s[1][kb] = f32x4{0.f, 0.f, 0.f, 0.f};
+#pragma unroll
+      for (int ks = 0; ks < KS; ++ks) {
+        const bf16x8 kf = *(const bf16x8*)(sK + (kb * 16 + l15) * LDK + ks * 32 + g * 8);
+        s[0][kb] = __builtin_amdgcn_mfma_f32_16x16x32_bf16(kf, qf[0][ks], s[0][kb], 0, 0, 0);
+        s[1][kb] = __builtin_amdgcn_mfma_f32_16x16x32_bf16(kf, qf[1][ks], s[1][kb], 0, 0, 0);
+      }
+    }
+    bf16x8 pf[2][2];
+#pragma unroll
+    for (int qb = 0; qb < 2; ++qb) {
+      if ((8 + sbq - u) * 64 - 63 >= 256) {
+#pragma unroll
+        for (int kb = 0; kb < 4; ++kb)
+#pragma unroll
+          for (int i = 0; i < 4; ++i) s[qb][kb][i] += bias_far;
+      } else {
+        const int dbase = (8 + sbq - u) * 64 + (wh * 32 + qb * 16 + l15) - g * 4 + 256;
+#pragma unroll
+        for (int kb = 0; kb < 4; ++kb)
+#pragma unroll
+          for (int i = 0; i < 4; ++i) s[qb][kb][i] += sBias[min(dbase - (kb * 16 + i), 512)];
+      }
+      float mx = -1e30f;
+#pragma unroll
+      for (int kb = 0; kb < 4; ++kb)
+#pragma unroll
+        for (int i = 0; i < 4; ++i) mx = fmaxf(mx, s[qb][kb][i]);
+      mx = fmaxf(mx, __shfl_xor(mx, 16));
+      mx = fmaxf(mx, __shfl_xor(mx, 32));
+      const float mn = fmaxf(m[qb], mx);
+      const float alpha = __builtin_amdgcn_exp2f(m[qb] - mn);
+      m[qb] = mn;
+      lsum[qb] *= alpha;
+#pragma unroll
+      for (int db = 0; db < DB; ++db) { o[qb][db][0] *= alpha; o[qb][db][1] *= alpha; o[qb][db][2] *= alpha; o[qb][db][3] *= alpha; }
+#pragma unroll
+      for (int k2 = 0; k2 < 2; ++k2) {
+        float pv[8];
+#pragma unroll
+        for (int i = 0; i < 4; ++i) {
+          pv[i] = __builtin_amdgcn_exp2f(s[qb][2 * k2][i] - mn);
+          pv[4 + i] = __builtin_amdgcn_exp2f(s[qb][2 * k2 + 1][i] - mn);
+        }
+#pragma unroll
+        for (int e = 0; e < 8; ++e) lsum[qb] += pv[e];
+        pf[qb][k2] = __builtin_bit_cast(bf16x8, pack8(pv));
+      }
+    }
+#pragma unroll
+    for (int db = 0; db < DB; ++db) {
+#pragma unroll
+      for (int k2 = 0; k2 < 2; ++k2) {
+        const u16* vp = sV + (db * 16 + l15) * 72 + k2 * 32 + g * 4;
+        const uint2 lo = *(const uint2*)vp, hi = *(const uint2*)(vp + 16);
+        uint4 vv; vv.x = lo.x; vv.y = lo.y; vv.z = hi.x; vv.w = hi.y;
+        const bf16x8 vf = __builtin_bit_cast(bf16x8, vv);
+        o[0][db] = __builtin_amdgcn_mfma_f32_16x16x32_bf16(vf, pf[0][k2], o[0][db], 0, 0, 0);
+        o[1][db] = __builtin_amdgcn_mfma_f32_16x16x32_bf16(vf, pf[1][k2], o[1][db], 0, 0, 0);
+      }
+    }
+  };
+  load_tile(u0, rkA, rvA);
+  if (u0 + 1 < U1) load_tile(u0 + 1, rkB, rvB);
+  for (int u = u0; u < U1; u += 2) {
+    __syncthreads();
+    store_tile(rkA, rvA);
+    __syncthreads();
+    if (u + 2 < U1) load_tile(u + 2, rkA, rvA);
+    compute_tile(u);
+    if (u + 1 < U1) {
+      __syncthreads();
+      store_tile(rkB, rvB);
+      __syncthreads();
+      if (u + 3 < U1) load_tile(u + 3, rkB, rvB);
+      compute_tile(u + 1);
+    }
+  }
+#pragma unroll
+  for (int qb = 0; qb < 2; ++qb) {
+    float ls = lsum[qb];
+    ls += __shfl_xor(ls, 16);
+    ls += __shfl_xor(ls, 32);
+    const float inv = 1.f / ls;
+    const int r = w * 32 + qb * 16 + l15;
+    const size_t ro = (size_t)r * 1024 + g * 4;
+    uint2 gall[DB];
+#pragma unroll
+    for (int db = 0; db < DB; ++db) gall[db] = *(const uint2*)(Gate + ro + db * 16);
+#pragma unroll
+    for (int db = 0; db < DB; ++db) {
+      const uint2 gv = gall[db];
+      uint2 ov;
+      ov.x = pack2(o[qb][db][0] * inv * __uint_as_float(gv.x << 16), o[qb][db][1] * inv * __uint_as_float(gv.x & 0xffff0000u));
+      ov.y = pack2(o[qb][db][2] * inv * __uint_as_float(gv.y << 16), o[qb][db][3] * inv * __uint_as_float(gv.y & 0xffff0000u));
+      *(uint2*)(Out + ((size_t)((okb >> 6) + (db >> 2)) * TOK + orow0 + r) * 64 + (db & 3) * 16 + g * 4) = ov;
+    }
+  }
+}
+
+DI void rnn_local_item(const Params& p, int bl, int c0, int n, const bf16x8 (&bR)[2][4], const bf16x8 (&bI)[2][4], unsigned char* smem) {
   const int tid = get_tid(), sbk = tid >> 8, tl = tid & 255, lane = tid & 63, w = tl >> 6, l15 = lane & 15, g = lane >> 4;
   unsigned char* sm = smem + sbk * 67584;
   float* sxc = (float*)sm;
@@ -658,15 +870,6 @@
 #pragma unroll
     for (int jb = 0; jb < 2; ++jb) { accR[tb][jb] = f32x4{0.f, 0.f, 0.f, 0.f}; accI[tb][jb] = f32x4{0.f, 0.f, 0.f, 0.f}; }
   {
-    bf16x8 bR[2][4], bI[2][4];
-#pragma unroll
-    for (int jb = 0; jb < 2; ++jb)
-#pragma unroll
-      for (int ks = 0; ks < 4; ++ks) {
-        const size_t off = (size_t)n * 16384 + (size_t)(32 * w + jb * 16 + l15) * 128 + ks * 32 + g * 8;
-        bR[jb][ks] = *(const bf16x8*)(p.wt_a() + off);
-        bI[jb][ks] = *(const bf16x8*)(p.wt_x() + off);
-      }
 #pragma unroll
     for (int tb = 0; tb < 4; ++tb)
 #pragma unroll
@@ -747,8 +950,12 @@
 }
 
 DI void step_mix(const Params& p, int pass, unsigned char* smem) {
-  constexpr int NB = GB * 32 * 8, NM = GB * 32 * 4, NR = GB * 32 * 8;
-  for (int it = blockIdx.x; it < NB + NM + NR; it += gridDim.x) {
+  constexpr int NB = GB * 16 * 8, NM = GB * 32 * 4, NR = GB * 32 * 8;
+  const bool rnn_first = ((blockIdx.x >> 3) & 1) != 0;
+#pragma unroll 1
+  for (int part = 0; part < 2; ++part) {
+  if ((part == 0) != rnn_first) {
+  for (int it = blockIdx.x; it < NB + NM; it += gridDim.x) {
     if (it < NM) {
       const int hh = it & 3, tt = (it >> 2) & 31, bl = it >> 7;
       const int bgl = pass * GB + bl;
@@ -758,76 +965,94 @@
                             p.mem_g(), tok, hh * 256, p.gms() + tok * 1024 + hh * 256, smem);
     } else if (it < NM + NB) {
       const int idx = it - NM;
-      const int hh = idx & 7, cc = (idx >> 3) & 31, bl = idx >> 8;
-      const int c0 = 2 * ((cc + 8 * bl) & 31);
+      const int hh = idx & 7, cq = (idx >> 3) & 15, bl = idx >> 7;
+      const int c0 = 4 * ((cq + 4 * bl) & 15);
       const size_t tok = (size_t)bl * 4096 + c0 * 64;
       const int u0 = c0 >= 8 ? 0 : 8 - c0;
       const u16* K0 = p.kn() + ((ptrdiff_t)bl * 4096 + (ptrdiff_t)(c0 - 8) * 64) * 1024 + hh * 128;
       const u16* V0 = p.vt() + (size_t)(bl * 8 + hh) * 128 * 4096 + (ptrdiff_t)(c0 - 8) * 64;
-      attn_core<128, true>(p.qn() + tok * 1024 + hh * 128, K0, V0, 4096, u0, 10, p.rel_bias + hh * 513, nullptr,
-                           p.att_g(), tok, hh * 128, p.gas() + tok * 1024 + hh * 128, smem);
-    } else {
+      band_core(p.qn() + tok * 1024 + hh * 128, K0, V0, u0, p.rel_bias + hh * 513, p.att_g(), tok, hh * 128,
+                p.gas() + tok * 1024 + hh * 128, smem);
+    }
+  }
+  } else {
+  int it = NB + NM + blockIdx.x;
+  if (it < NB + NM + NR) {
+    const int n = (it - NM - NB) & 7;
+    const int tid = get_tid(), lane = tid & 63, w = (tid & 255) >> 6, l15 = lane & 15, g = lane >> 4;
+    bf16x8 bR[2][4], bI[2][4];
+#pragma unroll
+    for (int jb = 0; jb < 2; ++jb)
+#pragma unroll
+      for (int ks = 0; ks < 4; ++ks) {
+        const size_t off = (size_t)n * 16384 + (size_t)(32 * w + jb * 16 + l15) * 128 + ks * 32 + g * 8;
+        bR[jb][ks] = *(const bf16x8*)(p.wt_a() + off);
+        bI[jb][ks] = *(const bf16x8*)(p.wt_x() + off);
+      }
+    for (; it < NB + NM + NR; it += gridDim.x) {
       const int idx = it - NM - NB;
-      const int n = idx & 7, cp = (idx >> 3) & 31, bl = idx >> 8;
-      rnn_local_item(p, bl, 2 * cp, n, smem);
-    }
+      const int cp = (idx >> 3) & 31, bl = idx >> 8;
+      rnn_local_item(p, bl, 2 * cp, n, bR, bI, smem);
+    }
+  }
+  }
   }
 }
 
 DI void step_rnnfin(const Params& p, unsigned char* smem) {
-  constexpr int NR = GB * 64 * 8;
   float* sP = (float*)smem;
-  const int tid = get_tid(), ch = tid & 127, q = tid >> 7;
-  for (int it = blockIdx.x; it < NR; it += gridDim.x) {
-    const int n = it & 7, c = (it >> 3) & 63, bl = it >> 9;
-    const int ch0 = n * 128;
-    float Aq = 1.f, Hq = 0.f;
+  const int tid = get_tid(), c8 = (tid & 127) * 8, q = tid >> 7;
+  for (int it = blockIdx.x; it < GB * 64; it += gridDim.x) {
+    const int c = it & 63, bl = it >> 6;
+    float Aq[8], Hq[8];
+#pragma unroll
+    for (int e = 0; e < 8; ++e) { Aq[e] = 1.f; Hq[e] = 0.f; }
     {
-      const float* pa = p.chA() + ((size_t)bl * 64) * 1024 + ch0 + ch;
-      const float* ph = p.chH() + ((size_t)bl * 64) * 1024 + ch0 + ch;
-      float av[16], hv[16];
-#pragma unroll
+      const float* pa = p.chA() + ((size_t)bl * 64) * 1024 + c8;
+      const float* ph = p.chH() + ((size_t)bl * 64) * 1024 + c8;
+#pragma unroll 4
       for (int j = 0; j < 16; ++j) {
         const int k = q * 16 + j;
         const int kk = k < c ? k : 0;
-        av[j] = pa[(size_t)kk * 1024];
-        hv[j] = ph[(size_t)kk * 1024];
-        if (k >= c) { av[j] = 1.f; hv[j] = 0.f; }
-      }
-#pragma unroll
-      for (int j = 0; j < 16; ++j) { Hq = Hq * av[j] + hv[j]; Aq *= av[j]; }
-    }
-    __syncthreads();
-    sP[(q * 2 + 0) * 128 + ch] = Aq;
-    sP[(q * 2 + 1) * 128 + ch] = Hq;
-    __syncthreads();
-    if (tid < 128) {
-      float carry = 0.f;
-#pragma unroll
-      for (int qq = 0; qq < 4; ++qq) carry = carry * sP[(qq * 2 + 0) * 128 + ch] + sP[(qq * 2 + 1) * 128 + ch];
-      sP[1024 + ch] = carry;
+        float4 a0 = *(const float4*)(pa + (size_t)kk * 1024), a1 = *(const float4*)(pa + (size_t)kk * 1024 + 4);
+        float4 h0 = *(const float4*)(ph + (size_t)kk * 1024), h1 = *(const float4*)(ph + (size_t)kk * 1024 + 4);
+        if (k >= c) { a0 = float4{1.f, 1.f, 1.f, 1.f}; a1 = a0; h0 = float4{0.f, 0.f, 0.f, 0.f}; h1 = h0; }
+        Hq[0] = Hq[0] * a0.x + h0.x; Hq[1] = Hq[1] * a0.y + h0.y; Hq[2] = Hq[2] * a0.z + h0.z; Hq[3] = Hq[3] * a0.w + h0.w;
+        Hq[4] = Hq[4] * a1.x + h1.x; Hq[5] = Hq[5] * a1.y + h1.y; Hq[6] = Hq[6] * a1.z + h1.z; Hq[7] = Hq[7] * a1.w + h1.w;
+        Aq[0] *= a0.x; Aq[1] *= a0.y; Aq[2] *= a0.z; Aq[3] *= a0.w; Aq[4] *= a1.x; Aq[5] *= a1.y; Aq[6] *= a1.z; Aq[7] *= a1.w;
+      }
     }
     __syncthreads();
     {
-      const int c8 = (tid & 15) * 8;
-      float cr[8];
-      {
-        const float4 c0 = *(const float4*)(sP + 1024 + c8), c1 = *(const float4*)(sP + 1024 + c8 + 4);
-        cr[0] = c0.x; cr[1] = c0.y; cr[2] = c0.z; cr[3] = c0.w; cr[4] = c1.x; cr[5] = c1.y; cr[6] = c1.z; cr[7] = c1.w;
-      }
-#pragma unroll
-      for (int i = 0; i < 2; ++i) {
-        const int row = (tid >> 4) + 32 * i;
-        const size_t tokr = (size_t)bl * 4096 + c * 64 + row;
-        const size_t o = tokr * 1024 + ch0 + c8;
-        float hl[8], cu[8], gr[8], ov[8];
-        unpack8(*(const uint4*)(p.hloc() + o), hl);
-        unpack8(*(const uint4*)(p.cuma() + o), cu);
-        unpack8(*(const uint4*)(p.grs() + o), gr);
-#pragma unroll
-        for (int e = 0; e < 8; ++e) ov[e] = (hl[e] + cu[e] * cr[e]) * gr[e];
-        *(uint4*)(p.rnn_g() + ((size_t)((ch0 + c8) >> 6) * TOK + tokr) * 64 + ((ch0 + c8) & 63)) = pack8(ov);
-      }
+      float* dA = sP + (q * 2 + 0) * 1024 + c8;
+      float* dH = sP + (q * 2 + 1) * 1024 + c8;
+      *(float4*)dA = float4{Aq[0], Aq[1], Aq[2], Aq[3]}; *(float4*)(dA + 4) = float4{Aq[4], Aq[5], Aq[6], Aq[7]};
+      *(float4*)dH = float4{Hq[0], Hq[1], Hq[2], Hq[3]}; *(float4*)(dH + 4) = float4{Hq[4], Hq[5], Hq[6], Hq[7]};
+    }
+    __syncthreads();
+    float cr[8];
+#pragma unroll
+    for (int e = 0; e < 8; ++e) cr[e] = 0.f;
+#pragma unroll
+    for (int qq = 0; qq < 4; ++qq) {
+      const float* sa_ = sP + (qq * 2 + 0) * 1024 + c8;
+      const float* sh_ = sP + (qq * 2 + 1) * 1024 + c8;
+      const float4 a0 = *(const float4*)sa_, a1 = *(const float4*)(sa_ + 4), h0 = *(const float4*)sh_, h1 = *(const float4*)(sh_ + 4);
+      cr[0] = cr[0] * a0.x + h0.x; cr[1] = cr[1] * a0.y + h0.y; cr[2] = cr[2] * a0.z + h0.z; cr[3] = cr[3] * a0.w + h0.w;
+      cr[4] = cr[4] * a1.x + h1.x; cr[5] = cr[5] * a1.y + h1.y; cr[6] = cr[6] * a1.z + h1.z; cr[7] = cr[7] * a1.w + h1.w;
+    }
+    const size_t tok = (size_t)bl * 4096 + c * 64 + q * 16;
+    u16* dst = p.rnn_g() + ((size_t)(c8 >> 6) * TOK + tok) * 64 + (c8 & 63);
+#pragma unroll 4
+    for (int t = 0; t < 16; ++t) {
+      const size_t o = (tok + t) * 1024 + c8;
+      float hl[8], cu[8], gr[8], ov[8];
+      unpack8(*(const uint4*)(p.hloc() + o), hl);
+      unpack8(*(const uint4*)(p.cuma() + o), cu);
+      unpack8(*(const uint4*)(p.grs() + o), gr);
+#pragma unroll
+      for (int e = 0; e < 8; ++e) ov[e] = (hl[e] + cu[e] * cr[e]) * gr[e];
+      *(uint4*)(dst + (size_t)t * 64) = pack8(ov);
     }
   }
 }
@@ -845,7 +1070,20 @@
       f32x16 acc[2][4];
       zero_acc(acc);
       gemm_kloop(A, (size_t)TOK * 64, W, (size_t)1024 * 64, 1024, acc, smem);
-      wave_epilogue(acc, smem, [&](int mi, const float* sW) {
+      uint4 gpre[8], ypre[8];
+      const int lane_ = get_tid() & 63, rsub_ = lane_ >> 3, chunk_ = lane_ & 7;
+      wave_epilogue_pre(acc, smem, [&](int mi) {
+        const size_t rowbase = (size_t)mt * 256 + wm * 64 + mi * 32;
+        const u16* gs = p.gsig() + rowbase * 3072 + b * 1024 + nt * 256 + wn * 128;
+        const u16* yt = ytmp + ((size_t)(t * 8 + wave) * 2 + mi) * 4096 + lane_ * 8;
+#pragma unroll
+        for (int i = 0; i < 4; ++i)
+#pragma unroll
+          for (int hf = 0; hf < 2; ++hf) {
+            gpre[i * 2 + hf] = *(const uint4*)(gs + (size_t)(i * 8 + rsub_) * 3072 + hf * 64 + chunk_ * 8);
+            if (b != 0) ypre[i * 2 + hf] = *(const uint4*)(yt + (i * 2 + hf) * 512);
+          }
+      }, [&](int mi, const float* sW) {
         const size_t rowbase = (size_t)mt * 256 + wm * 64 + mi * 32;
         const int cb = nt * 256 + wn * 128;
         const u16* gs = p.gsig() + rowbase * 3072 + b * 1024 + cb;
@@ -853,14 +1091,14 @@
         u16* yo = p.y();
         slab_rows(sW, [&](int row, int c, const float* v, int i_) {
           float gv[8], o[8];
-          unpack8(*(const uint4*)(gs + (size_t)row * 3072 + c), gv);
+          unpack8(gpre[i_ * 2 + (c >> 6)], gv);
           u16* yp = yt + (i_ * 2 + (c >> 6)) * 512;
           if (b == 0) {
 #pragma unroll
             for (int e = 0; e < 8; ++e) o[e] = v[e] * gv[e];
           } else {
             float yv_[8];
-            unpack8(*(const uint4*)yp, yv_);
+            unpack8(ypre[i_ * 2 + (c >> 6)], yv_);
 #pragma unroll
             for (int e = 0; e < 8; ++e) o[e] = yv_[e] + v[e] * gv[e];
           }
@@ -883,12 +1121,23 @@
     zero_acc(acc);
     gemm_kloop(p.y() + (size_t)mt * 256 * 64, (size_t)TOK * 64, p.wt_out() + (size_t)nt * 256 * 64, (size_t)1024 * 64, 1024, acc, smem);
     const int wave = get_tid() >> 6, wm = wave >> 1, wn = wave & 1;
-    wave_epilogue(acc, smem, [&](int mi, const float* sW) {
+    float4 xpre[8][2];
+    const int lane_ = get_tid() & 63, rsub_ = lane_ >> 3, chunk_ = lane_ & 7;
+    wave_epilogue_pre(acc, smem, [&](int mi) {
+      const float* xs = p.x + ((size_t)pass * TOK + (size_t)mt * 256 + wm * 64 + mi * 32) * 1024 + nt * 256 + wn * 128;
+#pragma unroll
+      for (int i = 0; i < 4; ++i)
+#pragma unroll
+        for (int hf = 0; hf < 2; ++hf) {
+          const float* s_ = xs + (size_t)(i * 8 + rsub_) * 1024 + hf * 64 + chunk_ * 8;
+          xpre[i * 2 + hf][0] = *(const float4*)s_;
+          xpre[i * 2 + hf][1] = *(const float4*)(s_ + 4);
+        }
+    }, [&](int mi, const float* sW) {
       const size_t gbase = ((size_t)pass * TOK + (size_t)mt * 256 + wm * 64 + mi * 32) * 1024 + nt * 256 + wn * 128;
-      const float* xs = p.x + gbase;
       float* dst = p.out + gbase;
       slab_rows(sW, [&](int row, int c, const float* v, int i_) {
-        const float4 x0 = *(const float4*)(xs + (size_t)row * 1024 + c), x1 = *(const float4*)(xs + (size_t)row * 1024 + c + 4);
+        const float4 x0 = xpre[i_ * 2 + (c >> 6)][0], x1 = xpre[i_ * 2 + (c >> 6)][1];
         float4 o0, o1;
         o0.x = x0.x + v[0]; o0.y = x0.y + v[1]; o0.z = x0.z + v[2]; o0.w = x0.w + v[3];
         o1.x = x1.x + v[4]; o1.y = x1.y + v[5]; o1.z = x1.z + v[6]; o1.w = x1.w + v[7];
@@ -913,13 +1162,17 @@
   const Params& p = p_in;
   unsigned* bar = (unsigned*)(p.ws + OFF_bar);
   unsigned nbar = 0;
+  __shared__ unsigned s_xb[4];
+  const unsigned xcc = (unsigned)__builtin_amdgcn_s_getreg((3 << 11) | 20) & 7u;
+  if (__builtin_amdgcn_workitem_id_x() == 0) { s_xb[0] = 0u; s_xb[1] = 0u; (void)xb_add(bar + XB_XCNT(xcc), 1u); }
+  __syncthreads();
   for (int step = p.step_lo; step < p.step_hi; ++step) {
     if (step == 0) step_prep(p, smem);
     else if (step == 1) step_memkv(p, smem);
     else {
       const int pass = (step - 2) / 5, ph = (step - 2) % 5;
 #ifdef DUP_PH
-      if (ph == DUP_PH) { run_phase(p, pass, ph, true, smem); ++nbar; fast_barrier(bar, nbar * gridDim.x); run_phase(p, pass, ph, false, smem); }
+      if (ph == DUP_PH) { run_phase(p, pass, ph, true, smem); ++nbar; xcd_barrier(bar, xcc, s_xb); run_phase(p, pass, ph, false, smem); }
       else
 #endif
       run_phase(p, pass, ph, true, smem);
@@ -927,7 +1180,7 @@
     if (step + 1 < p.step_hi) {
       if (p.step_hi < 0) grid.sync();
       if (step >= 2 && (step - 2) % 5 == 4) {   }
-      else { ++nbar; fast_barrier(bar, nbar * gridDim.x); }
+      else { ++nbar; xcd_barrier(bar, xcc, s_xb); }
     }
   }
 }
@@ -942,7 +1195,7 @@
     (void)hipOccupancyMaxActiveBlocksPerMultiprocessor(&per_cu, mega_kernel, 512, 0);
     if (per_cu > 1) per_cu = 1;
     if (per_cu < 1) per_cu = 1;
-    grid_blocks = cus * per_cu;
+    grid_blocks = (cus * per_cu) & ~7;
   }
   Params p{};
   const float* const* in = (const float* const*)d_in;
@@ -954,7 +1207,7 @@
   p.ws = (unsigned char*)d_ws;
   if (WS_NEED > ws_size) { fprintf(stderr, "workspace too small: need %llu have %zu\n", WS_NEED, ws_size); return; }
   p.step_lo = 0; p.step_hi = 2 + 5 * NPASS;
-  (void)hipMemsetAsync((unsigned char*)d_ws + OFF_bar, 0, 256, stream);
+  (void)hipMemsetAsync((unsigned char*)d_ws + OFF_bar, 0, 4096, stream);
   void* args[] = {&p};
   hipError_t e = hipLaunchCooperativeKernel((void*)mega_kernel, dim3(grid_blocks), dim3(512), args, 0, stream);
   if (e != hipSuccess) fprintf(stderr, "cooperative launch failed: %s (grid %d)\n", hipGetErrorString(e), grid_blocks);
```

New measurement: 3.764 ms. 1.11x faster.
